# Kernel tuning notes

Measured on AMD Instinct MI355X. Metric: run time of the kernel, lower is better.

Reference implementation:

```python
"""Hybrid decoder block (Hymba-style parallel head groups) with adaLN conditioning.

One residual layer:
  x <- x + gate_mix(c) * W_out[ concat( DilatedAttn(h), mLSTM(h) ) ],  h = adaLN(RMSNorm(x); c)
  x <- x + gate_ffn(c) * SwiGLU( adaLN(RMSNorm(x); c) )
The mixing width D_MODEL is split into two head groups fed by ONE combined input projection:
  * dilated sliding-window attention (LongNet mixture of (window, dilation) patterns), NoPE, QK-norm
  * mLSTM matrix memory (xLSTM), chunkwise-parallel with running-max stabiliser
Inputs:  x (BATCH, SEQ, D_MODEL) float32, c (BATCH, D_MODEL) float32, layer parameters stacked over DEPTH.
Output:  (BATCH, SEQ, D_MODEL).
"""
import jax, jax.numpy as jnp
from jax import lax
import numpy as np

D_MODEL = 1024
BATCH = 2
SEQ = 8192
DEPTH = 1

ATTN_WIDTH = D_MODEL // 2
ATTN_HEAD_DIM = 64
N_ATTN_HEADS = ATTN_WIDTH // ATTN_HEAD_DIM
MLSTM_WIDTH = D_MODEL - ATTN_WIDTH
N_MLSTM_HEADS = 4
MLSTM_HEAD_DIM = MLSTM_WIDTH // N_MLSTM_HEADS
MLSTM_CHUNK = 64
CONV_WIDTH = 4
DILATED_PATTERNS = ((128, 1), (512, 4), (2048, 16))
ATTN_BLOCK = 128
ATTN_SCALE = ATTN_HEAD_DIM ** -0.5
D_FF = ((8 * D_MODEL // 3 + 255) // 256) * 256
N_MOD = 6
RMS_EPS = 1e-6
IN_SPLITS = (ATTN_WIDTH, ATTN_WIDTH, ATTN_WIDTH,
             MLSTM_WIDTH, MLSTM_WIDTH, MLSTM_WIDTH,
             MLSTM_WIDTH,
             N_MLSTM_HEADS, N_MLSTM_HEADS)
IN_COLS = sum(IN_SPLITS)


def rms_norm(x, g):
    xf = x.astype(jnp.float32)
    y = xf * lax.rsqrt(jnp.mean(xf * xf, axis=-1, keepdims=True) + RMS_EPS)
    return (y * g.astype(jnp.float32)).astype(x.dtype)


def modulate(h, shift, scale):
    return h * (1 + scale[:, None, :]) + shift[:, None, :]


def causal_short_conv(x, w, b):
    S = x.shape[1]
    xp = jnp.pad(x, ((0, 0), (CONV_WIDTH - 1, 0), (0, 0)))
    y = b
    for j in range(CONV_WIDTH):
        y = y + xp[:, j:j + S] * w[j]
    return y


def dilated_branch(q, k, v, window, dilation):
    """Query t attends to t - j*dilation, j = 0..window//dilation (causal).
    Keys are gathered by stride: positions with equal residue t mod dilation form a
    subsequence on which the pattern is a banded window of window//dilation + 1 keys.
    q,k,v: (B,S,H,Dh). Returns normalised output (B,S,H,Dh) and log-sum-exp (B,S,H)."""
    B, S, H, Dh = q.shape
    n_back = window // dilation
    assert n_back <= ATTN_BLOCK and S % dilation == 0
    L = S // dilation
    nb = -(-L // ATTN_BLOCK)
    Lp = nb * ATTN_BLOCK

    def to_sub(t):
        t = t.reshape(B, L, dilation, H, Dh).transpose(0, 2, 1, 3, 4)
        t = jnp.pad(t, ((0, 0), (0, 0), (0, Lp - L), (0, 0), (0, 0)))
        return t.reshape(B, dilation, nb, ATTN_BLOCK, H, Dh)

    def with_prev(t):
        prev = jnp.pad(t, ((0, 0), (0, 0), (1, 0), (0, 0), (0, 0), (0, 0)))[:, :, :-1]
        return jnp.concatenate([prev, t], axis=3)

    qb = to_sub(q)
    kb = with_prev(to_sub(k))
    vb = with_prev(to_sub(v))
    s = jnp.einsum('brnqhd,brnkhd->brnhqk', qb, kb).astype(jnp.float32)
    qi = jnp.arange(ATTN_BLOCK)[:, None] + ATTN_BLOCK
    kj = jnp.arange(2 * ATTN_BLOCK)[None, :]
    rel = qi - kj
    band = (rel >= 0) & (rel <= n_back)
    valid = band[None] & ((jnp.arange(nb)[:, None, None] > 0) | (kj[None] >= ATTN_BLOCK))
    s = jnp.where(valid[None, None, :, None], s, -jnp.inf)
    lse = jax.nn.logsumexp(s, axis=-1)
    p = jnp.exp(s - lse[..., None])
    o = jnp.einsum('brnhqk,brnkhd->brnqhd', p.astype(v.dtype), vb)
    o = o.reshape(B, dilation, Lp, H, Dh)[:, :, :L]
    o = o.transpose(0, 2, 1, 3, 4).reshape(B, S, H, Dh)
    lse = lse.transpose(0, 1, 2, 4, 3).reshape(B, dilation, Lp, H)[:, :, :L]
    lse = lse.transpose(0, 2, 1, 3).reshape(B, S, H)
    return o, lse


def dilated_attention(q, k, v):
    """LongNet mixture: every head evaluates all (window, dilation) patterns; outputs are
    combined weighted by their softmax denominators (softmax over per-pattern lse)."""
    outs, lses = [], []
    for window, dilation in DILATED_PATTERNS:
        o, lse = dilated_branch(q, k, v, window, dilation)
        outs.append(o)
        lses.append(lse)
    w = jax.nn.softmax(jnp.stack(lses, axis=0), axis=0)
    return jnp.einsum('pbsh,pbshd->bshd', w.astype(v.dtype), jnp.stack(outs, axis=0))


def mlstm_chunkwise(q, k, v, log_i, log_f):
    """Stabilised mLSTM, chunkwise-parallel.
    q,k,v (B,NH,S,D) float32; log_i (exponential input gate pre-activation) and
    log_f (log sigmoid forget gate) (B,NH,S). Returns h_tilde = C_t q_t / max(|n_t.q_t|, 1)."""
    B, NH, S, D = q.shape
    L = MLSTM_CHUNK
    NC = S // L
    k = k * (D ** -0.5)

    def to_chunks(t):
        return jnp.moveaxis(t.reshape(B, NH, NC, L, *t.shape[3:]), 2, 0)

    xs = (to_chunks(q), to_chunks(k), to_chunks(v), to_chunks(log_i), to_chunks(log_f))
    causal = jnp.tril(jnp.ones((L, L), dtype=bool))

    def step(carry, inp):
        C, n, m = carry
        qc, kc, vc, ic, fc = inp
        b = jnp.cumsum(fc, axis=-1)
        log_d = b[..., :, None] - b[..., None, :] + ic[..., None, :]
        log_d = jnp.where(causal, log_d, -jnp.inf)
        m_inter = b + m[..., None]
        m_t = jnp.maximum(m_inter, jnp.max(log_d, axis=-1))
        d_mat = jnp.exp(log_d - m_t[..., None])
        inter = jnp.exp(m_inter - m_t)
        s_qk = jnp.einsum('bhtd,bhsd->bhts', qc, kc) * d_mat
        num = inter[..., None] * jnp.einsum('bhtd,bhde->bhte', qc, C) + jnp.einsum('bhts,bhse->bhte', s_qk, vc)
        nq = inter * jnp.einsum('bhtd,bhd->bht', qc, n) + jnp.sum(s_qk, axis=-1)
        h = num / jnp.maximum(jnp.abs(nq), jnp.exp(-m_t))[..., None]
        b_last = b[..., -1]
        w_log = b_last[..., None] - b + ic
        m_new = jnp.maximum(b_last + m, jnp.max(w_log, axis=-1))
        w = jnp.exp(w_log - m_new[..., None])
        decay = jnp.exp(b_last + m - m_new)
        C_new = decay[..., None, None] * C + jnp.einsum('bhs,bhsd,bhse->bhde', w, kc, vc)
        n_new = decay[..., None] * n + jnp.einsum('bhs,bhsd->bhd', w, kc)
        return (C_new, n_new, m_new), h

    init = (jnp.zeros((B, NH, D, D), jnp.float32),
            jnp.zeros((B, NH, D), jnp.float32),
            jnp.zeros((B, NH), jnp.float32))
    _, h = lax.scan(step, init, xs)
    return jnp.moveaxis(h, 0, 2).reshape(B, NH, S, D)


def token_mixer(h, w_in, w_conv, b_conv, b_igate, b_fgate, q_norm_g, k_norm_g, mlstm_norm_g, w_out):
    B, S, _ = h.shape
    xin = h @ w_in
    cuts = list(np.cumsum(IN_SPLITS)[:-1])
    qa, ka, va, qm, km, vm, og, ig, fg = jnp.split(xin, cuts, axis=-1)
    qa = rms_norm(qa.reshape(B, S, N_ATTN_HEADS, ATTN_HEAD_DIM), q_norm_g) * ATTN_SCALE
    ka = rms_norm(ka.reshape(B, S, N_ATTN_HEADS, ATTN_HEAD_DIM), k_norm_g)
    va = va.reshape(B, S, N_ATTN_HEADS, ATTN_HEAD_DIM)
    attn = dilated_attention(qa, ka, va).reshape(B, S, ATTN_WIDTH)
    qkm = jax.nn.silu(causal_short_conv(jnp.concatenate([qm, km], axis=-1), w_conv, b_conv))
    qm, km = jnp.split(qkm, 2, axis=-1)

    def heads(t):
        return t.reshape(B, S, N_MLSTM_HEADS, MLSTM_HEAD_DIM).transpose(0, 2, 1, 3).astype(jnp.float32)

    log_i = (ig + b_igate).astype(jnp.float32).transpose(0, 2, 1)
    log_f = jax.nn.log_sigmoid((fg + b_fgate).astype(jnp.float32)).transpose(0, 2, 1)
    hm = mlstm_chunkwise(heads(qm), heads(km), heads(vm), log_i, log_f)
    hm = hm.transpose(0, 2, 1, 3).astype(h.dtype)
    hm = rms_norm(hm, mlstm_norm_g.reshape(N_MLSTM_HEADS, MLSTM_HEAD_DIM)).reshape(B, S, MLSTM_WIDTH)
    hm = jax.nn.sigmoid(og) * hm
    return jnp.concatenate([attn, hm], axis=-1) @ w_out


def swiglu(h, w_gate, w_up, w_down):
    return (jax.nn.silu(h @ w_gate) * (h @ w_up)) @ w_down


def setup_inputs(seed: int = 0) -> dict:
    key = jax.random.key(seed)
    ks = jax.random.split(key, 20)
    f32 = jnp.float32
    D = D_MODEL

    def nrm(k, shape, scale):
        return jax.random.normal(k, shape, f32) * scale

    b_ada = nrm(ks[15], (DEPTH, N_MOD * D), 0.02)
    gate_cols = jnp.zeros((N_MOD, D), f32).at[2].set(1.0).at[5].set(1.0).reshape(-1)
    b_ada = b_ada + gate_cols
    f_bias = jnp.linspace(3.0, 6.0, N_MLSTM_HEADS, dtype=f32)[None, :]
    return {
        "x": nrm(ks[0], (BATCH, SEQ, D), 1.0),
        "c": nrm(ks[1], (BATCH, D), 1.0),
        "g_mix": 1.0 + nrm(ks[2], (DEPTH, D), 0.02),
        "w_in": nrm(ks[3], (DEPTH, D, IN_COLS), D ** -0.5),
        "w_conv": nrm(ks[4], (DEPTH, CONV_WIDTH, 2 * MLSTM_WIDTH), CONV_WIDTH ** -0.5),
        "b_conv": nrm(ks[5], (DEPTH, 2 * MLSTM_WIDTH), 0.02),
        "b_igate": nrm(ks[6], (DEPTH, N_MLSTM_HEADS), 0.1),
        "b_fgate": f_bias + nrm(ks[7], (DEPTH, N_MLSTM_HEADS), 0.1),
        "q_norm_g": 1.0 + nrm(ks[8], (DEPTH, ATTN_HEAD_DIM), 0.02),
        "k_norm_g": 1.0 + nrm(ks[9], (DEPTH, ATTN_HEAD_DIM), 0.02),
        "mlstm_norm_g": 1.0 + nrm(ks[10], (DEPTH, MLSTM_WIDTH), 0.02),
        "w_out": nrm(ks[11], (DEPTH, D, D), D ** -0.5),
        "g_ffn": 1.0 + nrm(ks[12], (DEPTH, D), 0.02),
        "w_gate": nrm(ks[13], (DEPTH, D, D_FF), D ** -0.5),
        "w_up": nrm(ks[14], (DEPTH, D, D_FF), D ** -0.5),
        "w_down": nrm(ks[16], (DEPTH, D_FF, D), D_FF ** -0.5),
        "w_ada": nrm(ks[17], (DEPTH, D, N_MOD * D), 0.1 * D ** -0.5),
        "b_ada": b_ada,
    }


def reference(x, c, g_mix, w_in, w_conv, b_conv, b_igate, b_fgate, q_norm_g, k_norm_g,
              mlstm_norm_g, w_out, g_ffn, w_gate, w_up, w_down, w_ada, b_ada):
    for l in range(DEPTH):
        mod = jax.nn.silu(c) @ w_ada[l] + b_ada[l]
        sh_m, sc_m, gt_m, sh_f, sc_f, gt_f = jnp.split(mod, N_MOD, axis=-1)
        h = modulate(rms_norm(x, g_mix[l]), sh_m, sc_m)
        y = token_mixer(h, w_in[l], w_conv[l], b_conv[l], b_igate[l], b_fgate[l],
                        q_norm_g[l], k_norm_g[l], mlstm_norm_g[l], w_out[l])
        x = x + gt_m[:, None, :] * y
        h = modulate(rms_norm(x, g_ffn[l]), sh_f, sc_f)
        x = x + gt_f[:, None, :] * swiglu(h, w_gate[l], w_up[l], w_down[l])
    return x
```

## Files before the change

kernel.hip:

```cpp
#include <hip/hip_runtime.h>
#include <cstdio>
#include <cstdint>

namespace pg8 {
#define PG8_LAS __attribute__((address_space(3)))
typedef unsigned short bf16_t;
typedef short bf16x8 __attribute__((ext_vector_type(8)));
typedef float f32x4 __attribute__((ext_vector_type(4)));
typedef unsigned u32x4 __attribute__((ext_vector_type(4)));
constexpr int BM = 256, BK = 64, HALF = 128, HTB = HALF * BK * 2  , STAGE_BYTES = 8 * HTB, NXCD = 8, WGM = 8;

__host__ __device__ __forceinline__ int lds_byte(int r, int c) { const int st = (r >> 4) * 2 + (c >> 5), rr = r & 15, cc = c & 31, ob = rr * 64 + cc * 2; return st * 1024 + (ob ^ (((ob >> 9) & 1) << 5)); }
__host__ __device__ __forceinline__ void stage_rc(int b, int& R, int& C) { const int st = b / 1024, sb = b % 1024, swz = sb ^ (((sb >> 9) & 1) << 5); R = (st >> 1) * 16 + swz / 64; C = (st & 1) * 32 + (swz % 64) / 2; }
__host__ __device__ __forceinline__ int perm32(int rho) { const int n = rho >> 4, i = rho & 15; return 8 * (i >> 2) + 4 * n + (i & 3); }

struct Unit { int pm, pn, half; };
struct Gemm { const bf16_t* A; const bf16_t* Bt; int M, N, K; };

struct StaticOrder {
    int nM, nN, nwg, G, c; bool half_tail;
    __host__ __device__ void init(int M, int N, int G_, int c_, bool half_tail_ = false) { nM = M / BM; nN = N / BM; nwg = nM * nN; G = G_; c = c_; half_tail = half_tail_ && (nwg % G_) * 2 == G_; }
    __host__ __device__ bool next(int i, Unit& u) const {
        long L = (long)i * G + c; u.half = -1;
        if (half_tail && L >= (long)(nwg / G) * G) { if (i > nwg / G) return false; L = (long)(nwg / G) * G + (c >> 1); u.half = c & 1; }
        if (L >= nwg) return false;
        int wgid = (int)L; { const int q = nwg / NXCD, r = nwg % NXCD, xcd = wgid % NXCD, off = wgid / NXCD; wgid = (xcd < r ? xcd * (q + 1) : r * (q + 1) + (xcd - r) * q) + off; }
        const int nig = WGM * nN, gid = wgid / nig, fm = gid * WGM, gsz = (nM - fm) < WGM ? (nM - fm) : WGM;
        u.pm = fm + ((wgid % nig) % gsz); u.pn = (wgid % nig) / gsz; return true;
    }
    __device__ __forceinline__ void a_ready(const Unit&) const {}
    __device__ __forceinline__ void done(const Unit&) const {}
};

__device__ __forceinline__ unsigned cvt_pk_bf16(float lo, float hi) { unsigned r; asm volatile("v_cvt_pk_bf16_f32 %0, %1, %2" : "=v"(r) : "v"(lo), "v"(hi)); return r; }
typedef float f32x2 __attribute__((ext_vector_type(2)));
struct EpiBf16 {
    static constexpr bool PERM = true, AFTER_DRAIN = false;
    bf16_t* O; int ldc; unsigned obytes;
    __device__ __forceinline__ void operator()(const f32x4 (&acc)[2][2][4][2], const Unit& u, int wr, int wc, int fr, int fq) const {
        const int row0 = u.pm * BM + wr * 64 + fr; const int col0 = u.pn * BM + wc * 32 + 8 * fq;
        const __amdgpu_buffer_rsrc_t rs = __builtin_amdgcn_make_buffer_rsrc(O, 0, obytes, 0x00020000);
#pragma unroll
        for (int ai = 0; ai < 2; ++ai)
#pragma unroll
            for (int m = 0; m < 4; ++m) { const unsigned voff = (unsigned)(((size_t)(row0 + ai * HALF + m * 16) * ldc + col0) * 2);
#pragma unroll
                for (int bj = 0; bj < 2; ++bj) { const f32x4 v0 = acc[ai][bj][m][0], v1 = acc[ai][bj][m][1];
                    u32x4 w; w.x = cvt_pk_bf16(v0[0], v0[1]); w.y = cvt_pk_bf16(v0[2], v0[3]); w.z = cvt_pk_bf16(v1[0], v1[1]); w.w = cvt_pk_bf16(v1[2], v1[3]);
                    __builtin_amdgcn_raw_buffer_store_b128(w, rs, voff + bj * HALF * 2, 0, 16); } }
    }
};
__device__ __forceinline__ float silu_f(float x) { return x * __builtin_amdgcn_rcpf(1.0f + __builtin_amdgcn_exp2f(-1.44269504089f * x)); }
struct EpiSwiGLU {
    static constexpr bool PERM = true, AFTER_DRAIN = false;
    bf16_t* O; int ldc; unsigned obytes;
    __device__ __forceinline__ void operator()(const f32x4 (&acc)[2][2][4][2], const Unit& u, int wr, int wc, int fr, int fq) const {
        const int row0 = u.pm * BM + (u.half > 0 ? HALF : 0) + wr * 64 + fr; const int col0 = u.pn * HALF + wc * 32 + 8 * fq;
        const __amdgpu_buffer_rsrc_t rs = __builtin_amdgcn_make_buffer_rsrc(O, 0, obytes, 0x00020000);
#pragma unroll
        for (int ai = 0; ai < 2; ++ai) { if (ai == 1 && u.half >= 0) break;
#pragma unroll
            for (int m = 0; m < 4; ++m) { const unsigned voff = (unsigned)(((size_t)(row0 + ai * HALF + m * 16) * ldc + col0) * 2);
                const f32x4 g0 = acc[ai][0][m][0], g1 = acc[ai][0][m][1], u0 = acc[ai][1][m][0], u1 = acc[ai][1][m][1];
                u32x4 w; w.x = cvt_pk_bf16(silu_f(g0[0]) * u0[0], silu_f(g0[1]) * u0[1]); w.y = cvt_pk_bf16(silu_f(g0[2]) * u0[2], silu_f(g0[3]) * u0[3]);
                w.z = cvt_pk_bf16(silu_f(g1[0]) * u1[0], silu_f(g1[1]) * u1[1]); w.w = cvt_pk_bf16(silu_f(g1[2]) * u1[2], silu_f(g1[3]) * u1[3]);
                __builtin_amdgcn_raw_buffer_store_b128(w, rs, voff, 0, 16); } }
    }
};
template <class Epi, class Sched, bool ALIGN_EPI = false, bool SP2 = false>
__device__ __forceinline__ void gemm_phase(PG8_LAS unsigned char* lds, const Gemm g, const Sched& S, const Epi& E) {
    const int tid = threadIdx.x, wid = __builtin_amdgcn_readfirstlane(tid >> 6), lane = tid & 63, wr = wid >> 2, wc = wid & 3, fr = lane & 15, fq = lane >> 4;
    const int K = g.K, nt = K / BK;
    unsigned voffA[2], voffB[2];
#pragma unroll
    for (int i = 0; i < 2; ++i) { int R, C; stage_rc(tid * 16 + i * 8192, R, C); const int Rb = Epi::PERM ? ((R & ~31) + perm32(R & 31)) : R;
        voffA[i] = (unsigned)(R * K + C) * 2u; voffB[i] = (unsigned)(Rb * K + C) * 2u; }
    const size_t kstep = (size_t)(BK * 2);
    const size_t hstep = (size_t)HALF * K * 2;
    const size_t tstep = 2 * hstep;
    const unsigned ldsw = (unsigned)wid * 1024u;
    const int aoff = lds_byte(wr * 64 + fr, fq * 8), boff = lds_byte(wc * 32 + fr, fq * 8);
#define PG8_SA(b, h) (((b) * 2 + (h)) * HTB)
#define PG8_SB(b, h) ((4 + (b) * 2 + (h)) * HTB)
#define PG8_STAGE(bufoff, gbase, voff) do { _Pragma("unroll") for (int _i = 0; _i < 2; ++_i) \
        __builtin_amdgcn_global_load_lds((const unsigned*)((const char*)(gbase) + (voff)[_i]), (PG8_LAS unsigned*)(lds + (bufoff) + ldsw + _i * 8192), 16, 0, 0); } while (0)
#define PG8_LDA(dst, b, h) do { _Pragma("unroll") for (int m = 0; m < 4; ++m) _Pragma("unroll") for (int k = 0; k < 2; ++k) dst[m][k] = *(const PG8_LAS bf16x8*)(lds + PG8_SA(b, h) + aoff + m * 2048 + k * 1024); } while (0)
#define PG8_LDB(dst, b, h) do { _Pragma("unroll") for (int n = 0; n < 2; ++n) _Pragma("unroll") for (int k = 0; k < 2; ++k) dst[n][k] = *(const PG8_LAS bf16x8*)(lds + PG8_SB(b, h) + boff + n * 2048 + k * 1024); } while (0)
#define PG8_MMA(ai, bj, At, Bt) do { __builtin_amdgcn_s_setprio(1); _Pragma("unroll") for (int m = 0; m < 4; ++m) _Pragma("unroll") for (int n = 0; n < 2; ++n) _Pragma("unroll") for (int k = 0; k < 2; ++k) \
        acc[ai][bj][m][n] = __builtin_amdgcn_mfma_f32_16x16x32_bf16(Bt[n][k], At[m][k], acc[ai][bj][m][n], 0, 0, 0); __builtin_amdgcn_s_setprio(0); } while (0)
#define PG8_WAIT_V(n) asm volatile("s_waitcnt vmcnt(" #n ")" ::: "memory")
#define PG8_WAIT_L(n) asm volatile("s_waitcnt lgkmcnt(" #n ")" ::: "memory")
#define PG8_BAR __builtin_amdgcn_s_barrier()
#define PG8_SCHED __builtin_amdgcn_sched_barrier(0)
    Unit cur, nxt; int ui = 0;
    if (!S.next(0, cur)) return;
    f32x4 acc[2][2][4][2];
#pragma unroll
    for (int a = 0; a < 2; ++a)
#pragma unroll
        for (int b = 0; b < 2; ++b)
#pragma unroll
            for (int m = 0; m < 4; ++m)
#pragma unroll
                for (int n = 0; n < 2; ++n) acc[a][b][m][n] = (f32x4){0.f, 0.f, 0.f, 0.f};
    bf16x8 At[4][2], B0[2][2], B1[2][2];
    const char* cA = (const char*)g.A + (size_t)cur.pm * tstep + (cur.half > 0 ? hstep : 0); const char* cB = (const char*)g.Bt + (size_t)cur.pn * tstep;
    size_t hsAc = cur.half >= 0 ? 0 : hstep;
    S.a_ready(cur);
    if constexpr (SP2) {
        PG8_STAGE(PG8_SB(0, 0), cB, voffB); PG8_STAGE(PG8_SB(0, 1), cB + hstep, voffB); PG8_STAGE(PG8_SA(0, 0), cA, voffA); PG8_STAGE(PG8_SA(0, 1), cA + hsAc, voffA);
        if (wr == 1) PG8_BAR;
        PG8_WAIT_V(2); PG8_BAR;
        PG8_STAGE(PG8_SB(1, 0), cB + kstep, voffB); PG8_STAGE(PG8_SA(1, 0), cA + kstep, voffA); PG8_STAGE(PG8_SB(1, 1), cB + hstep + kstep, voffB);
        PG8_WAIT_V(6); PG8_BAR;
    } else {
        PG8_STAGE(PG8_SB(0, 0), cB, voffB); PG8_STAGE(PG8_SA(0, 0), cA, voffA); PG8_STAGE(PG8_SB(0, 1), cB + hstep, voffB); PG8_STAGE(PG8_SA(0, 1), cA + hstep, voffA);
        if (wr == 1) PG8_BAR;
        PG8_WAIT_V(4); PG8_BAR;
        PG8_STAGE(PG8_SB(1, 0), cB + kstep, voffB); PG8_STAGE(PG8_SA(1, 0), cA + kstep, voffA); PG8_STAGE(PG8_SB(1, 1), cB + hstep + kstep, voffB);
        PG8_WAIT_V(6); PG8_BAR;
    }
    for (;;) {
        const bool has_next = S.next(ui + 1, nxt);
        const char* nA = has_next ? (const char*)g.A + (size_t)nxt.pm * tstep + (nxt.half > 0 ? hstep : 0) : cA; const char* nB = has_next ? (const char*)g.Bt + (size_t)nxt.pn * tstep : cB;
        const size_t hsAn = has_next ? (nxt.half >= 0 ? 0 : hstep) : hsAc; const bool full = cur.half < 0;
        for (int t = 0; t < nt; t += 2) {
            const bool last = (t == nt - 2);
            const char* a1 = cA + (size_t)(t + 1) * kstep;
            const char* a2 = last ? nA : cA + (size_t)(t + 2) * kstep; const char* b2 = last ? nB : cB + (size_t)(t + 2) * kstep;
            const char* a3 = a2 + kstep; const char* b3 = b2 + kstep;
            if (last && has_next) S.a_ready(nxt);
            if constexpr (SP2) {
            PG8_LDB(B0, 0, 0); PG8_LDB(B1, 0, 1); PG8_SCHED; PG8_LDA(At, 0, 0); PG8_STAGE(PG8_SA(1, 1), a1 + hsAc, voffA);
            PG8_WAIT_V(8); PG8_WAIT_L(0); PG8_BAR; PG8_MMA(0, 0, At, B0); PG8_MMA(0, 1, At, B1); PG8_BAR; PG8_SCHED;
            PG8_LDA(At, 0, 1); PG8_STAGE(PG8_SB(0, 0), b2, voffB); PG8_STAGE(PG8_SB(0, 1), b2 + hstep, voffB); PG8_STAGE(PG8_SA(0, 0), a2, voffA);
            PG8_WAIT_V(8); PG8_WAIT_L(0); PG8_BAR; if (full) { PG8_MMA(1, 0, At, B0); PG8_MMA(1, 1, At, B1); } PG8_BAR; PG8_SCHED;
            PG8_LDB(B0, 1, 0); PG8_LDB(B1, 1, 1); PG8_SCHED; PG8_LDA(At, 1, 0); PG8_STAGE(PG8_SA(0, 1), a2 + (last ? hsAn : hsAc), voffA);
            PG8_WAIT_V(8); PG8_WAIT_L(0); PG8_BAR; PG8_MMA(0, 0, At, B0); PG8_MMA(0, 1, At, B1); PG8_BAR; PG8_SCHED;
            PG8_LDA(At, 1, 1); PG8_STAGE(PG8_SB(1, 0), b3, voffB); PG8_STAGE(PG8_SB(1, 1), b3 + hstep, voffB); PG8_STAGE(PG8_SA(1, 0), a3, voffA);
            PG8_WAIT_V(8); PG8_WAIT_L(0); PG8_BAR; if (full) { PG8_MMA(1, 0, At, B0); PG8_MMA(1, 1, At, B1); } PG8_BAR; PG8_SCHED;
            } else {
            PG8_LDB(B0, 0, 0); PG8_SCHED; PG8_LDA(At, 0, 0); PG8_STAGE(PG8_SA(1, 1), a1 + hstep, voffA);
            PG8_WAIT_L(8); PG8_BAR; PG8_WAIT_L(0); PG8_MMA(0, 0, At, B0); PG8_BAR; PG8_SCHED;
            PG8_LDB(B1, 0, 1); PG8_STAGE(PG8_SB(0, 0), b2, voffB);
            PG8_BAR; PG8_WAIT_L(0); PG8_MMA(0, 1, At, B1); PG8_BAR;
            PG8_LDA(At, 0, 1); PG8_STAGE(PG8_SA(0, 0), a2, voffA);
            PG8_BAR; PG8_WAIT_L(0); PG8_MMA(1, 0, At, B0); PG8_BAR; PG8_SCHED;
            PG8_STAGE(PG8_SB(0, 1), b2 + hstep, voffB);
            PG8_WAIT_V(6); PG8_BAR; PG8_MMA(1, 1, At, B1); PG8_BAR;
            PG8_LDB(B0, 1, 0); PG8_SCHED; PG8_LDA(At, 1, 0); PG8_STAGE(PG8_SA(0, 1), a2 + hstep, voffA);
            PG8_WAIT_L(8); PG8_BAR; PG8_WAIT_L(0); PG8_MMA(0, 0, At, B0); PG8_BAR; PG8_SCHED;
            PG8_LDB(B1, 1, 1); PG8_STAGE(PG8_SB(1, 0), b3, voffB);
            PG8_BAR; PG8_WAIT_L(0); PG8_MMA(0, 1, At, B1); PG8_BAR;
            PG8_LDA(At, 1, 1); PG8_STAGE(PG8_SA(1, 0), a3, voffA);
            PG8_BAR; PG8_WAIT_L(0); PG8_MMA(1, 0, At, B0); PG8_BAR; PG8_SCHED;
            PG8_STAGE(PG8_SB(1, 1), b3 + hstep, voffB);
            PG8_WAIT_V(6); PG8_BAR; PG8_MMA(1, 1, At, B1); PG8_BAR;
            }
        }
        if constexpr (ALIGN_EPI) { if (wr == 0) PG8_BAR; }
        if constexpr (!Epi::AFTER_DRAIN) { E(acc, cur, wr, wc, fr, fq); S.done(cur); }
        if (!has_next) break;
#pragma unroll
        for (int a = 0; a < 2; ++a)
#pragma unroll
            for (int b = 0; b < 2; ++b)
#pragma unroll
                for (int m = 0; m < 4; ++m)
#pragma unroll
                    for (int n = 0; n < 2; ++n) acc[a][b][m][n] = (f32x4){0.f, 0.f, 0.f, 0.f};
        cur = nxt; cA = nA; cB = nB; hsAc = hsAn; ++ui;
        if constexpr (ALIGN_EPI) { if (wr == 1) PG8_BAR; }
    }
    PG8_WAIT_V(0);
    if constexpr (!ALIGN_EPI) { if (wr == 0) PG8_BAR; }
    PG8_BAR;
    if constexpr (Epi::AFTER_DRAIN) { E.fused(acc, cur, wr, wc, fr, fq, lds, wid, lane); S.done(cur); }
#undef PG8_SA
#undef PG8_SB
#undef PG8_STAGE
#undef PG8_LDA
#undef PG8_LDB
#undef PG8_MMA
#undef PG8_WAIT_V
#undef PG8_WAIT_L
#undef PG8_BAR
#undef PG8_SCHED
}
}

constexpr int NWAVES = 8;
constexpr int BATCH = 2, SEQ = 8192, D = 1024, M = BATCH * SEQ;
constexpr int INC = 3592, NIN = 3584, FF = 2816, NGU = 2 * FF, NMOD = 6 * D;
constexpr int C_QA = 0, C_KA = 512, C_VA = 1024, C_QM = 1536, C_KM = 2048, C_VM = 2560, C_OG = 3072;
constexpr float RMS_EPS = 1e-6f;
constexpr size_t MiB = 1u << 20;
constexpr size_t WS_CTL = 0, CTL_ZERO_BYTES = 32 * 1024;
constexpr size_t WS_MOD = 1 * MiB;
constexpr size_t WS_GATES = 1 * MiB + 512 * 1024;
constexpr size_t WS_WIN = 2 * MiB, WS_WOUT = 9 * MiB, WS_WGU = 11 * MiB, WS_WDN = 22 * MiB;
constexpr size_t WS_STC = 28 * MiB, WS_STN = 44 * MiB, WS_STS = 44 * MiB + 512 * 1024;
constexpr size_t WS_XN = 48 * MiB;
constexpr size_t WS_CAT = 80 * MiB;
constexpr size_t WS_XIN = 112 * MiB;
constexpr size_t WS_H = 112 * MiB;
constexpr size_t WS_X1B = 200 * MiB;
constexpr size_t WS_AUX = 232 * MiB;
constexpr size_t WS_END = 256 * MiB;
static_assert(WS_WDN + (size_t)D * FF * 2 <= WS_STC && WS_XIN + (size_t)M * NIN * 2 <= 224 * MiB && WS_H + (size_t)M * FF * 2 <= WS_X1B && WS_X1B + (size_t)M * D * 2 <= WS_AUX, "ws map");
constexpr int CW_TMO = 0, CW_CODE = 1, CW_READY = 32, CW_MODCNT = 64, CW_BAR = 4096;
constexpr unsigned CW_MAGIC = 0x600DF00Du;
constexpr int RING_OFF = 0, RING_BYTES = 131072;
constexpr int LDSCTL_OFF = 147456, MISC_OFF = LDSCTL_OFF + 320;
constexpr int LDS_BYTES = LDSCTL_OFF + 4096;
#define GAS __attribute__((address_space(1)))
#define LAS __attribute__((address_space(3)))
typedef unsigned short bf16;
typedef unsigned v4u __attribute__((ext_vector_type(4)));
typedef unsigned v2u __attribute__((ext_vector_type(2)));
typedef float f32x4 __attribute__((ext_vector_type(4)));
typedef short bf16x8 __attribute__((ext_vector_type(8)));
typedef GAS unsigned gu32;
#define RLX_AGENT __ATOMIC_RELAXED, __HIP_MEMORY_SCOPE_AGENT
#define LDS_WAIT() asm volatile("s_waitcnt lgkmcnt(0)" ::: "memory")
#define VM_WAIT() asm volatile("s_waitcnt vmcnt(0)" ::: "memory")
#define WG_BAR() do { asm volatile("s_waitcnt lgkmcnt(0)" ::: "memory"); __builtin_amdgcn_s_barrier(); asm volatile("" ::: "memory"); } while (0)
typedef __bf16 bf16n2 __attribute__((ext_vector_type(2)));
__device__ __forceinline__ unsigned f2bf(float f) { return (unsigned)__builtin_bit_cast(unsigned short, (__bf16)f); }
__device__ __forceinline__ unsigned pk2(float lo, float hi) { const bf16n2 v = {(__bf16)lo, (__bf16)hi}; return __builtin_bit_cast(unsigned, v); }
typedef short s16x4 __attribute__((ext_vector_type(4)));
__device__ __forceinline__ v2u lds_tr16(const LAS unsigned char* p) { return __builtin_bit_cast(v2u, __builtin_amdgcn_ds_read_tr16_b64_v4i16((LAS s16x4*)p)); }
__device__ __forceinline__ void st16_wt(void* base, unsigned nbytes, size_t byte_off, v4u v) {
    const __amdgpu_buffer_rsrc_t rs = __builtin_amdgcn_make_buffer_rsrc(base, 0, (int)nbytes, 0x00020000);
    __builtin_amdgcn_raw_buffer_store_b128(v, rs, (unsigned)byte_off, 0, 16);
}
__device__ __forceinline__ float bf2f(unsigned short u) { return __builtin_bit_cast(float, (unsigned)u << 16); }
__device__ __forceinline__ float bflo(unsigned w) { return __builtin_bit_cast(float, w << 16); }
__device__ __forceinline__ float bfhi(unsigned w) { return __builtin_bit_cast(float, w & 0xffff0000u); }
typedef unsigned u32x2_t __attribute__((ext_vector_type(2)));
template <int CTRL> __device__ __forceinline__ float dppf(float v) { return __builtin_bit_cast(float, __builtin_amdgcn_update_dpp(0, __builtin_bit_cast(int, v), CTRL, 0xF, 0xF, true)); }
template <int CTRL> __device__ __forceinline__ float dppf_old(float old, float v) { return __builtin_bit_cast(float, __builtin_amdgcn_update_dpp(__builtin_bit_cast(int, old), __builtin_bit_cast(int, v), CTRL, 0xF, 0xF, false)); }
constexpr int DPP_X1 = 0xB1, DPP_X2 = 0x4E, DPP_HMIR = 0x141, DPP_MIR = 0x140, DPP_ROR8 = 0x128;
__device__ __forceinline__ float sum_x16(float v) { const unsigned b = __builtin_bit_cast(unsigned, v); const u32x2_t r = __builtin_amdgcn_permlane16_swap(b, b, false, false); const unsigned a0 = r[0], a1 = r[1]; return __builtin_bit_cast(float, a0) + __builtin_bit_cast(float, a1); }
__device__ __forceinline__ float sum_x32(float v) { const unsigned b = __builtin_bit_cast(unsigned, v); const u32x2_t r = __builtin_amdgcn_permlane32_swap(b, b, false, false); const unsigned a0 = r[0], a1 = r[1]; return __builtin_bit_cast(float, a0) + __builtin_bit_cast(float, a1); }
__device__ __forceinline__ float max_x16(float v) { const unsigned b = __builtin_bit_cast(unsigned, v); const u32x2_t r = __builtin_amdgcn_permlane16_swap(b, b, false, false); const unsigned a0 = r[0], a1 = r[1]; return fmaxf(__builtin_bit_cast(float, a0), __builtin_bit_cast(float, a1)); }
__device__ __forceinline__ float max_x32(float v) { const unsigned b = __builtin_bit_cast(unsigned, v); const u32x2_t r = __builtin_amdgcn_permlane32_swap(b, b, false, false); const unsigned a0 = r[0], a1 = r[1]; return fmaxf(__builtin_bit_cast(float, a0), __builtin_bit_cast(float, a1)); }
__device__ __forceinline__ float shfl_x16(float v, int lane) { const unsigned b = __builtin_bit_cast(unsigned, v); const u32x2_t r = __builtin_amdgcn_permlane16_swap(b, b, false, false); const unsigned a0 = r[0], a1 = r[1]; return __builtin_bit_cast(float, (lane & 16) ? a0 : a1); }
__device__ __forceinline__ float shfl_x32(float v, int lane) { const unsigned b = __builtin_bit_cast(unsigned, v); const u32x2_t r = __builtin_amdgcn_permlane32_swap(b, b, false, false); const unsigned a0 = r[0], a1 = r[1]; return __builtin_bit_cast(float, (lane & 32) ? a0 : a1); }
__device__ __forceinline__ float grp8_sum(float v) { v += dppf<DPP_X1>(v); v += dppf<DPP_X2>(v); v += dppf<DPP_HMIR>(v); return v; }
__device__ __forceinline__ float grp16_sum(float v) { v = grp8_sum(v); v += dppf<DPP_MIR>(v); return v; }
__device__ __forceinline__ float wave_sum(float v) { v = grp16_sum(v); v = sum_x16(v); return sum_x32(v); }
__device__ __forceinline__ float lane_bcast(float v, int l) { return __builtin_bit_cast(float, __builtin_amdgcn_readlane(__builtin_bit_cast(int, v), l)); }
__device__ __forceinline__ float wave_scan_sum(float v, int lane) {
    v += dppf<0x111>(v); v += dppf<0x112>(v); v += dppf<0x114>(v); v += dppf<0x118>(v);
    const float s0 = lane_bcast(v, 15), s1 = lane_bcast(v, 31), s2 = lane_bcast(v, 47); const int row = lane >> 4;
    return v + (row == 0 ? 0.f : row == 1 ? s0 : row == 2 ? s0 + s1 : (s0 + s1) + s2);
}
__device__ __forceinline__ float wave_scan_max(float v, int lane) {
    const float ninf = -INFINITY;
    v = fmaxf(v, dppf_old<0x111>(ninf, v)); v = fmaxf(v, dppf_old<0x112>(ninf, v)); v = fmaxf(v, dppf_old<0x114>(ninf, v)); v = fmaxf(v, dppf_old<0x118>(ninf, v));
    const float s0 = lane_bcast(v, 15), s1 = lane_bcast(v, 31), s2 = lane_bcast(v, 47); const int row = lane >> 4;
    return fmaxf(v, row == 0 ? ninf : row == 1 ? s0 : row == 2 ? fmaxf(s0, s1) : fmaxf(fmaxf(s0, s1), s2));
}
__device__ __forceinline__ float silu(float x) { return x / (1.0f + __expf(-x)); }
__device__ __forceinline__ float sigmoidf_(float x) { return 1.0f / (1.0f + __expf(-x)); }
__device__ __forceinline__ float log_sigmoid(float z) { return fminf(z, 0.f) - log1pf(__expf(-fabsf(z))); }

#define XB_TMO      128
#define XB_XCNT(j)  (256  + 64 * (j))
#define XB_XSUB(j)  (1280 + 64 * (j))
#define XB_XGEN(j)  (2304 + 64 * (j))
#define XB_TOP      3328
#define XB_TOPGEN   3392
#define XCD_BAR_WORDS 3456
#define XB_SPIN_CAP (1u << 18)

__device__ __forceinline__ unsigned xb_ld(unsigned* p)              { return __hip_atomic_load(p, __ATOMIC_RELAXED, __HIP_MEMORY_SCOPE_AGENT); }
__device__ __forceinline__ unsigned xb_add(unsigned* p, unsigned v) { return __hip_atomic_fetch_add(p, v, __ATOMIC_RELAXED, __HIP_MEMORY_SCOPE_AGENT); }
__device__ __forceinline__ unsigned xb_xcc_id() { return (unsigned)__builtin_amdgcn_s_getreg((3 << 11) | 20) & 0xFu; }
#define XB_SPIN(cond, bar) do { unsigned _sp = 0; while (cond) { __builtin_amdgcn_s_sleep(1); \
    if ((++_sp & 255u) == 0u) { if (xb_ld(&(bar)[XB_TMO])) break; if (_sp > XB_SPIN_CAP) { atomicAdd(&(bar)[XB_TMO], 1u); break; } } } } while (0)

struct XcdBarrier {
    unsigned* bar; unsigned x;
    volatile LAS unsigned* st;
};

__device__ __forceinline__ XcdBarrier xcd_barrier_post(unsigned* bar, volatile LAS unsigned* st) {
    XcdBarrier b; b.bar = bar; b.x = xb_xcc_id(); b.st = st;
    if (threadIdx.x == 0) (void)xb_add(&bar[XB_XCNT(b.x)], 1u);
    return b;
}
__device__ __forceinline__ void xcd_barrier_complete(unsigned* bar, unsigned x, unsigned& nloc, unsigned& nx) {
    const unsigned G = gridDim.x * gridDim.y * gridDim.z;
    unsigned sum, cnt, mine, sp = 0u;
    for (;;) {
        sum = 0u; cnt = 0u; mine = 0u;
#pragma unroll
        for (unsigned j = 0; j < 16; ++j) { const unsigned c = xb_ld(&bar[XB_XCNT(j)]); sum += c; cnt += (c > 0u) ? 1u : 0u; mine = (j == x) ? c : mine; }
        if (sum == G) break;
        __builtin_amdgcn_s_sleep(1);
        if ((++sp & 255u) == 0u) { if (xb_ld(&bar[XB_TMO])) break; if (sp > XB_SPIN_CAP) { atomicAdd(&bar[XB_TMO], 1u); break; } }
    }
    nloc = mine > 0u ? mine : 1u; nx = cnt > 0u ? cnt : 1u;
}

template <int MODE = 0>
__device__ __forceinline__ void xcd_barrier(const XcdBarrier& b) {
    asm volatile("s_waitcnt vmcnt(0)" ::: "memory");
    __syncthreads();
    if (threadIdx.x < 64) {
        unsigned* bar = b.bar; const int lane = (int)threadIdx.x;
        unsigned gen = 0u;
        if (lane == 0) {
            __builtin_amdgcn_s_waitcnt(0);
            unsigned nloc = b.st[0], nx = b.st[1];
            if (nloc == 0u) { xcd_barrier_complete(bar, b.x, nloc, nx); unsigned mask = 0u;
#pragma unroll
                for (unsigned j = 0; j < 16; ++j) mask |= (xb_ld(&bar[XB_XCNT(j)]) > 0u ? 1u : 0u) << j;
                b.st[0] = nloc; b.st[1] = nx; b.st[2] = mask; }
            const unsigned old = xb_add(&bar[XB_XSUB(b.x)], 1u);
            gen = old / nloc;
            if (old + 1u == (gen + 1u) * nloc) {
                if (!(MODE & 1)) __builtin_amdgcn_fence(__ATOMIC_RELEASE, "agent");
                asm volatile("s_waitcnt vmcnt(0)" ::: "memory");
                xb_add(&bar[XB_XGEN(b.x)], 1u);
            }
        }
        gen = (unsigned)__builtin_amdgcn_readfirstlane((int)gen);
        const bool watch = lane < 16 && ((b.st[2] >> (lane & 15)) & 1u) != 0u;
        unsigned sp = 0u;
        for (;;) {
            const bool ok = !watch || xb_ld(&bar[XB_XGEN(lane & 15)]) > gen;
            if (__all(ok)) break;
            __builtin_amdgcn_s_sleep(4);
            if ((++sp & 255u) == 0u) { if (__builtin_amdgcn_readfirstlane((int)xb_ld(&bar[XB_TMO])) != 0) break; if (sp > XB_SPIN_CAP) { if (lane == 0) atomicAdd(&bar[XB_TMO], 1u); break; } }
        }
        if (!(MODE & 2)) __builtin_amdgcn_fence(__ATOMIC_ACQUIRE, "agent");
        asm volatile("s_waitcnt vmcnt(0)" ::: "memory");
    }
    __syncthreads();
}
struct Frame {
    LAS unsigned char* lds; volatile LAS unsigned* MISC; gu32* ctl;
    int tid, lane, wave, vcu, G;
    const float *x, *c, *g_mix, *w_in, *w_conv, *b_conv, *b_ig, *b_fg, *qn_g, *kn_g, *mn_g, *w_out, *g_ffn, *w_gate, *w_up, *w_down, *w_ada, *b_ada;
    float* out; unsigned char* ws;
};

template <int MODE>
__device__ __forceinline__ void p0_transpose_item(const float* W, int K, int ldw, int nblk, bf16* WT, unsigned wt_bytes, LAS float* scr, int item, int lane) {
    const int kb = item / nblk, nb = item % nblk, k0 = 64 * kb, n0 = 32 * nb;
    float tv[32];
#pragma unroll
    for (int i = 0; i < 32; ++i) tv[i] = __builtin_nontemporal_load(W + (size_t)(k0 + 2 * i + (lane >> 5)) * ldw + n0 + (lane & 31));
#pragma unroll
    for (int i = 0; i < 32; ++i) scr[(2 * i + (lane >> 5)) * 33 + (lane & 31)] = tv[i];
    LDS_WAIT(); asm volatile("" ::: "memory");
    const int c = lane & 7;
#pragma unroll
    for (int j = 0; j < 4; ++j) { const int n = (lane >> 3) + 8 * j; const LAS float* s = scr + (8 * c) * 33 + n;
        v4u o; o.x = pk2(s[0 * 33], s[1 * 33]); o.y = pk2(s[2 * 33], s[3 * 33]); o.z = pk2(s[4 * 33], s[5 * 33]); o.w = pk2(s[6 * 33], s[7 * 33]);
        int row = n0 + n; if (MODE) row = ((row >> 7) << 8) + (row & 127) + (MODE == 2 ? 128 : 0);
        st16_wt(WT, wt_bytes, ((size_t)row * K + k0 + 8 * c) * 2, o); }
    LDS_WAIT(); asm volatile("" ::: "memory");
}
__device__ __forceinline__ void p0_prologue(Frame& F) {
    {
        LAS float* red = (LAS float*)(F.lds + RING_OFF);
        float* mod = (float*)(F.ws + WS_MOD);
        for (int cg = blockIdx.x; cg < 256; cg += F.G) {
            const int n0 = 24 * cg;
            float acc[2][24];
#pragma unroll
            for (int i = 0; i < 24; ++i) { acc[0][i] = 0.f; acc[1][i] = 0.f; }
            for (int k = F.tid; k < D; k += NWAVES * 64) {
                const float s0 = silu(F.c[k]), s1 = silu(F.c[D + k]);
                const f32x4* wr = (const f32x4*)(F.w_ada + (size_t)k * NMOD + n0);
#pragma unroll
                for (int i = 0; i < 6; ++i) { const f32x4 w = __builtin_nontemporal_load(wr + i);
#pragma unroll
                    for (int e = 0; e < 4; ++e) { acc[0][4 * i + e] += s0 * w[e]; acc[1][4 * i + e] += s1 * w[e]; } }
            }
#pragma unroll
            for (int i = 0; i < 24; ++i) { acc[0][i] = wave_sum(acc[0][i]); acc[1][i] = wave_sum(acc[1][i]); }
            if (F.lane == 0) {
#pragma unroll
                for (int i = 0; i < 24; ++i) { red[F.wave * 48 + i] = acc[0][i]; red[F.wave * 48 + 24 + i] = acc[1][i]; } }
            __syncthreads();
            if (F.tid < 48) { float s = 0.f;
#pragma unroll
                for (int w = 0; w < NWAVES; ++w) s += red[w * 48 + F.tid];
                const int b = F.tid / 24, n = n0 + F.tid % 24; mod[b * NMOD + n] = s + F.b_ada[n]; }
            __syncthreads();
        }
    }
}
__device__ __forceinline__ void p0_mod_wide(Frame& F, int j) {
    LAS float* red = (LAS float*)(F.lds + RING_OFF);
    LAS float* scl = (LAS float*)(F.lds + RING_OFF + 32768);
    float* mod = (float*)(F.ws + WS_MOD);
    for (int i = F.tid; i < 2 * D; i += NWAVES * 64) scl[i] = silu(F.c[i]);
    __syncthreads();
    const int t = F.tid, q = t % 12, r = t / 12;
    if (t < 504) {
        f32x4 a0 = (f32x4){0.f, 0.f, 0.f, 0.f}, a1 = a0;
        const float* wp = F.w_ada + 48 * j + 4 * q;
#pragma unroll 5
        for (int k = r; k < D; k += 42) { const f32x4 w = __builtin_nontemporal_load((const f32x4*)(wp + (size_t)k * NMOD)); a0 += w * scl[k]; a1 += w * scl[D + k]; }
        *(LAS f32x4*)(red + (r * 12 + q) * 8) = a0; *(LAS f32x4*)(red + (r * 12 + q) * 8 + 4) = a1;
    }
    __syncthreads();
    if (t < 96) { const int b = t / 48, col = t % 48, qq = col >> 2, e = col & 3; float s = 0.f;
        for (int rr = 0; rr < 42; ++rr) s += red[(rr * 12 + qq) * 8 + b * 4 + e];
        mod[b * NMOD + 48 * j + col] = s + F.b_ada[48 * j + col]; }
    __syncthreads();
}
__device__ __forceinline__ void p0_win_copy(Frame& F, int wg0, int nwg) {
    LAS float* scr = (LAS float*)(F.lds + RING_OFF + F.wave * 16384);
    if ((int)blockIdx.x < wg0 || (int)blockIdx.x >= wg0 + nwg) return;
    const int gw = ((int)blockIdx.x - wg0) * NWAVES + F.wave, NGW = nwg * NWAVES;
    constexpr int I_IN = (D / 64) * (NIN / 32);
    bf16* Win_t = (bf16*)(F.ws + WS_WIN);
    for (int it = gw; it < I_IN; it += NGW) p0_transpose_item<0>(F.w_in, D, INC, NIN / 32, Win_t, (unsigned)(NIN * D * 2), scr, it, F.lane);
}
__device__ __forceinline__ void p0_late_weights(Frame& F, int first) {
    LAS float* scr = (LAS float*)(F.lds + RING_OFF + F.wave * 16384);
    const int nwg = F.G - first; if ((int)blockIdx.x < first || nwg <= 0) return;
    const int gw = ((int)blockIdx.x - first) * NWAVES + F.wave, NGW = nwg * NWAVES;
    constexpr int I_OUT = (D / 64) * (D / 32), I_G = (D / 64) * (FF / 32), I_DN = (FF / 64) * (D / 32);
    constexpr int NITEMS = I_OUT + 2 * I_G + I_DN;
    bf16* Wout_t = (bf16*)(F.ws + WS_WOUT); bf16* Wgu_t = (bf16*)(F.ws + WS_WGU); bf16* Wdn_t = (bf16*)(F.ws + WS_WDN);
    for (int it = gw; it < NITEMS; it += NGW) {
        int r = it;
        if (r < I_OUT) { p0_transpose_item<0>(F.w_out, D, D, D / 32, Wout_t, (unsigned)(D * D * 2), scr, r, F.lane); continue; } r -= I_OUT;
        if (r < I_G) { p0_transpose_item<1>(F.w_gate, D, FF, FF / 32, Wgu_t, (unsigned)(NGU * D * 2), scr, r, F.lane); continue; } r -= I_G;
        if (r < I_G) { p0_transpose_item<2>(F.w_up, D, FF, FF / 32, Wgu_t, (unsigned)(NGU * D * 2), scr, r, F.lane); continue; } r -= I_G;
        p0_transpose_item<0>(F.w_down, FF, D, D / 32, Wdn_t, (unsigned)(D * FF * 2), scr, r, F.lane);
    }
}
template <bool GATES, bool SRCB16 = false>
__device__ __forceinline__ void norm_rows(Frame& F, const float* src, const float* g, const float* mshift, const float* mscale, bf16* XN, float* gates) {
    LAS float* gwl = (LAS float*)(F.lds + RING_OFF);
    if (GATES) {
        for (int i = F.tid; i < 8 * D; i += NWAVES * 64) { const int k = i >> 3, j = i & 7; gwl[j * D + k] = F.w_in[(size_t)k * INC + NIN + j]; }
        __syncthreads();
    }
    const int gw = F.vcu * NWAVES + F.wave, NGW = F.G * NWAVES;
    f32x4 gs[4], sh[4]; int bcur = -1;
    for (int m = gw; m < M; m += 2 * NGW) {
        const int m2 = m + NGW; const bool has2 = m2 < M;
        f32x4 v[4], v2[4];
        if (SRCB16) {
            const GAS v2u* xr = (const GAS v2u*)((const bf16*)src + (size_t)m * D) + F.lane; const GAS v2u* xr2 = (const GAS v2u*)((const bf16*)src + (size_t)(has2 ? m2 : m) * D) + F.lane;
#pragma unroll
            for (int j = 0; j < 4; ++j) { const v2u a = xr[64 * j], b2 = xr2[64 * j]; v[j] = (f32x4){bflo(a.x), bfhi(a.x), bflo(a.y), bfhi(a.y)}; v2[j] = (f32x4){bflo(b2.x), bfhi(b2.x), bflo(b2.y), bfhi(b2.y)}; }
        } else {
            const GAS f32x4* xr = (const GAS f32x4*)(src + (size_t)m * D) + F.lane; const GAS f32x4* xr2 = (const GAS f32x4*)(src + (size_t)(has2 ? m2 : m) * D) + F.lane;
#pragma unroll
            for (int j = 0; j < 4; ++j) { v[j] = __builtin_nontemporal_load(xr + 64 * j); v2[j] = __builtin_nontemporal_load(xr2 + 64 * j); }
        }
#pragma unroll 1
        for (int half = 0; half < 2; ++half) {
            if (half == 1 && !has2) break;
            const int mm = half ? m2 : m; const int b = mm / SEQ;
            if (b != bcur) { bcur = b;
#pragma unroll
                for (int j = 0; j < 4; ++j) { const int k0 = 256 * j + 4 * F.lane; gs[j] = *(const f32x4*)(g + k0) * (*(const f32x4*)(mscale + (size_t)b * NMOD + k0) + 1.0f); sh[j] = *(const f32x4*)(mshift + (size_t)b * NMOD + k0); } }
            float ss = 0.f;
#pragma unroll
            for (int j = 0; j < 4; ++j) { if (half) v[j] = v2[j]; ss += (v[j].x * v[j].x + v[j].y * v[j].y) + (v[j].z * v[j].z + v[j].w * v[j].w); }
            const float rstd = 1.0f / sqrtf(wave_sum(ss) * (1.f / D) + RMS_EPS);
            float ga[8];
#pragma unroll
            for (int c = 0; c < 8; ++c) ga[c] = 0.f;
            GAS unsigned long long* o8 = (GAS unsigned long long*)(XN + (size_t)mm * D) + F.lane;
#pragma unroll
            for (int j = 0; j < 4; ++j) {
                const int k0 = 256 * j + 4 * F.lane;
                const f32x4 h = (v[j] * rstd) * gs[j] + sh[j];
                o8[64 * j] = (unsigned long long)pk2(h.x, h.y) | ((unsigned long long)pk2(h.z, h.w) << 32);
                if (GATES) {
#pragma unroll
                    for (int c = 0; c < 8; ++c) { const f32x4 w4 = *(const LAS f32x4*)(gwl + c * D + k0); ga[c] += (h.x * w4.x + h.y * w4.y) + (h.z * w4.z + h.w * w4.w); }
                }
            }
            if (GATES) {
                const bool up = F.lane & 32, b4 = F.lane & 16, b3 = F.lane & 8;
                float k4[4], k2[2];
#pragma unroll
                for (int i = 0; i < 4; ++i) { const float snd = up ? ga[i] : ga[4 + i]; k4[i] = (up ? ga[4 + i] : ga[i]) + shfl_x32(snd, F.lane); }
#pragma unroll
                for (int i = 0; i < 2; ++i) { const float snd = b4 ? k4[i] : k4[2 + i]; k2[i] = (b4 ? k4[2 + i] : k4[i]) + shfl_x16(snd, F.lane); }
                float gv = (b3 ? k2[1] : k2[0]) + dppf<DPP_ROR8>(b3 ? k2[0] : k2[1]);
                gv = grp8_sum(gv);
                if ((F.lane & 7) == 0) { const int c = 4 * (F.lane >> 5) + 2 * ((F.lane >> 4) & 1) + ((F.lane >> 3) & 1);
                    gates[(size_t)mm * 8 + c] = c < 4 ? gv + F.b_ig[c] : log_sigmoid(gv + F.b_fg[c - 4]); }
            }
        }
    }
}
namespace pg8 {
struct EpiResToB16 {
    static constexpr bool PERM = true, AFTER_DRAIN = false;
    const float* base; bf16_t* out; int ldc; const float* gate; int gate_stride; int rows_per_batch; size_t out_bytes;
    __device__ __forceinline__ void operator()(const f32x4 (&acc)[2][2][4][2], const Unit& u, int wr, int wc, int fr, int fq) const {
        const int col0 = u.pn * BM + wc * 32 + 8 * fq; const int b = (u.pm * BM) / rows_per_batch;
        f32x4 gv[2][2];
#pragma unroll
        for (int bj = 0; bj < 2; ++bj)
#pragma unroll
            for (int n = 0; n < 2; ++n) gv[bj][n] = *(const f32x4*)(gate + (size_t)b * gate_stride + col0 + bj * HALF + n * 4);
#pragma unroll
        for (int ai = 0; ai < 2; ++ai)
#pragma unroll
            for (int m = 0; m < 4; ++m) { const size_t off = (size_t)(u.pm * BM + ai * HALF + wr * 64 + m * 16 + fr) * ldc + col0;
#pragma unroll
                for (int bj = 0; bj < 2; ++bj) { const f32x4 b0 = __builtin_nontemporal_load((const f32x4*)(base + off + bj * HALF)), b1 = __builtin_nontemporal_load((const f32x4*)(base + off + bj * HALF + 4));
                    const f32x4 o0 = b0 + gv[bj][0] * acc[ai][bj][m][0], o1 = b1 + gv[bj][1] * acc[ai][bj][m][1];
                    u32x4 w; w.x = cvt_pk_bf16(o0[0], o0[1]); w.y = cvt_pk_bf16(o0[2], o0[3]); w.z = cvt_pk_bf16(o1[0], o1[1]); w.w = cvt_pk_bf16(o1[2], o1[3]);
                    st16_wt(out, (unsigned)out_bytes, (off + bj * HALF) * 2, __builtin_bit_cast(v4u, w)); } }
    }
};
struct EpiResFromB16 {
    static constexpr bool PERM = true, AFTER_DRAIN = false;
    const bf16_t* base; float* out; int ldc; const float* gate; int gate_stride; int rows_per_batch;
    __device__ __forceinline__ void operator()(const f32x4 (&acc)[2][2][4][2], const Unit& u, int wr, int wc, int fr, int fq) const {
        const int col0 = u.pn * BM + wc * 32 + 8 * fq; const int b = (u.pm * BM) / rows_per_batch;
        f32x4 gv[2][2];
#pragma unroll
        for (int bj = 0; bj < 2; ++bj)
#pragma unroll
            for (int n = 0; n < 2; ++n) gv[bj][n] = *(const f32x4*)(gate + (size_t)b * gate_stride + col0 + bj * HALF + n * 4);
#pragma unroll
        for (int ai = 0; ai < 2; ++ai)
#pragma unroll
            for (int m = 0; m < 4; ++m) { const size_t off = (size_t)(u.pm * BM + ai * HALF + wr * 64 + m * 16 + fr) * ldc + col0;
#pragma unroll
                for (int bj = 0; bj < 2; ++bj) { const u32x4 bw = __builtin_nontemporal_load((const u32x4*)(base + off + bj * HALF));
                    const f32x4 b0 = (f32x4){bflo(bw.x), bfhi(bw.x), bflo(bw.y), bfhi(bw.y)}, b1 = (f32x4){bflo(bw.z), bfhi(bw.z), bflo(bw.w), bfhi(bw.w)};
                    __builtin_nontemporal_store(b0 + gv[bj][0] * acc[ai][bj][m][0], (f32x4*)(out + off + bj * HALF)); __builtin_nontemporal_store(b1 + gv[bj][1] * acc[ai][bj][m][1], (f32x4*)(out + off + bj * HALF + 4)); } }
    }
};
}
constexpr int AT_KROWS = 256, AT_KSTR = 144  , AT_VSTR = 144  ;
constexpr int AT_VT_OFF = AT_KROWS * AT_KSTR, AT_BUF = AT_VT_OFF + AT_KROWS * AT_VSTR;
constexpr int AT_RK_OFF = LDSCTL_OFF + 1024;
static_assert(2 * AT_BUF <= LDSCTL_OFF && AT_RK_OFF + 2 * AT_KROWS * 4 <= LDS_BYTES, "attention LDS double buffer");
constexpr int AT_UNITS = 3 * 16 * 64;
struct AtUnit { int p, b, h, r, rho, i0; };
__device__ __forceinline__ AtUnit at_decode(int u) { AtUnit U; U.p = u >> 10; const int bh = (u >> 6) & 15, cb = u & 63; U.b = bh >> 3; U.h = bh & 7;
    const int sh = 2 * U.p; U.r = 1 << sh; const int nbc = 64 >> sh; U.rho = cb / nbc; U.i0 = 128 * (cb % nbc); return U; }
__device__ __forceinline__ void at_prefetch(const Frame& F, const bf16* XIN, int u, v4u (&pk)[4], v4u (&pv)[4], v4u (&pq)[2]) {
    const AtUnit U = at_decode(u); const int w = F.wave, fr = F.lane & 15, g = F.lane >> 4;
    const int kr0 = F.tid >> 3, c = F.tid & 7;
    const bf16* row0 = XIN + ((long)U.b * SEQ + (long)(U.i0 - 128 + kr0) * U.r + U.rho) * NIN + U.h * 64 + 8 * c;
    const long step = (long)64 * U.r * NIN;
#pragma unroll
    for (int it = 0; it < 4; ++it) { pk[it] = (v4u){0u, 0u, 0u, 0u}; pv[it] = (v4u){0u, 0u, 0u, 0u};
        if (U.i0 - 128 + kr0 + 64 * it >= 0) { pk[it] = *(const v4u*)(row0 + it * step + C_KA); pv[it] = *(const v4u*)(row0 + it * step + C_VA); } }
    const bf16* qrow = XIN + ((size_t)U.b * SEQ + (size_t)(U.i0 + 16 * w + fr) * U.r + U.rho) * NIN + C_QA + U.h * 64 + 8 * g;
    pq[0] = *(const v4u*)qrow; pq[1] = *(const v4u*)(qrow + 32);
}
struct AtCarry { bf16x8 qf[2]; };
template <bool CMB>
__device__ __forceinline__ void at_stage(const Frame& F, const bf16* OP, const float* LSE, int u, int buf, const v4u (&pk)[4], const v4u (&pv)[4], const v4u (&pq)[2], const float (&gqk)[16], AtCarry& C) {
    LAS unsigned char* KL = F.lds + RING_OFF + buf * AT_BUF; LAS unsigned char* VL = KL + AT_VT_OFF; LAS float* RK = (LAS float*)(F.lds + AT_RK_OFF) + buf * AT_KROWS;
    const int lane = F.lane, w = F.wave, fr = lane & 15, g = lane >> 4;
    const AtUnit U = at_decode(u);
#pragma unroll
    for (int it = 0; it < 4; ++it) { const int kr = (F.tid >> 3) + 64 * it, c = F.tid & 7;
        const v4u kv = pk[it];
        float ss = 0.f;
#pragma unroll
        for (int e = 0; e < 4; ++e) { const unsigned ke = kv[e]; const bf16n2 k2 = __builtin_bit_cast(bf16n2, ke);     ss = __builtin_amdgcn_fdot2_f32_bf16(k2, k2, ss, false); }
        ss = grp8_sum(ss);
        *(LAS v4u*)(KL + kr * AT_KSTR + c * 16) = kv;
        *(LAS v4u*)(VL + kr * AT_VSTR + c * 16) = pv[it];
        if (c == 0) RK[kr] = __builtin_amdgcn_rsqf(ss * (1.f / 64) + RMS_EPS); }
    {
        float qv[16]; float ss = 0.f;
#pragma unroll
        for (int ks = 0; ks < 2; ++ks)
#pragma unroll
            for (int e = 0; e < 4; ++e) { qv[8 * ks + 2 * e] = bflo(pq[ks][e]); qv[8 * ks + 2 * e + 1] = bfhi(pq[ks][e]); }
#pragma unroll
        for (int i = 0; i < 16; ++i) ss += qv[i] * qv[i];
        ss = sum_x32(sum_x16(ss));
        const float rq = (0.125f * 1.44269504089f) * __builtin_amdgcn_rsqf(ss * (1.f / 64) + RMS_EPS);
#pragma unroll
        for (int ks = 0; ks < 2; ++ks) { v4u o;
#pragma unroll
            for (int e = 0; e < 4; ++e) o[e] = pk2(qv[8 * ks + 2 * e] * rq * gqk[8 * ks + 2 * e], qv[8 * ks + 2 * e + 1] * rq * gqk[8 * ks + 2 * e + 1]);
            C.qf[ks] = __builtin_bit_cast(bf16x8, o); }
    }
}
template <bool CMB>
__device__ __forceinline__ void at_compute(const Frame& F, bf16* OP, float* LSE, bf16* CAT, int u, int buf, const AtCarry& C) {
    const LAS unsigned char* KL = F.lds + RING_OFF + buf * AT_BUF; const LAS unsigned char* VL = KL + AT_VT_OFF; const LAS float* RK = (const LAS float*)(F.lds + AT_RK_OFF) + buf * AT_KROWS;
    const int lane = F.lane, w = F.wave, fr = lane & 15, g = lane >> 4;
    const AtUnit U = at_decode(u);
    const size_t mq = (size_t)U.b * SEQ + (size_t)(U.i0 + 16 * w + fr) * U.r + U.rho;
    v2u co[2][4]; float cl[2];
    if (CMB) {
#pragma unroll
        for (int q = 0; q < 2; ++q) { cl[q] = LSE[((size_t)(q + 1) * M + mq) * 8 + U.h];
#pragma unroll
            for (int dt = 0; dt < 4; ++dt) co[q][dt] = *(const v2u*)(OP + ((size_t)(q + 1) * M + mq) * 512 + U.h * 64 + 16 * dt + 4 * g); } }
    f32x4 sacc[9];
#pragma unroll
    for (int kt = 0; kt < 9; ++kt) { sacc[kt] = (f32x4){0.f, 0.f, 0.f, 0.f};
#pragma unroll
        for (int ks = 0; ks < 2; ++ks) { const bf16x8 a = *(const LAS bf16x8*)(KL + (16 * w + 16 * kt + fr) * AT_KSTR + (32 * ks + 8 * g) * 2);
            sacc[kt] = __builtin_amdgcn_mfma_f32_16x16x32_bf16(a, C.qf[ks], sacc[kt], 0, 0, 0); }
        sacc[kt] = sacc[kt] * *(const LAS f32x4*)(RK + 16 * w + 16 * kt + 4 * g); }
#pragma unroll
    for (int rr = 0; rr < 4; ++rr) { if (fr > 4 * g + rr) sacc[0][rr] = -INFINITY; if (fr < 4 * g + rr) sacc[8][rr] = -INFINITY; }
    if (U.i0 == 0) {
#pragma unroll
        for (int kt = 0; kt < 9; ++kt)
#pragma unroll
            for (int rr = 0; rr < 4; ++rr) if (16 * w + 16 * kt + 4 * g + rr < 128) sacc[kt][rr] = -INFINITY;
    }
    float mx = -INFINITY;
#pragma unroll
    for (int kt = 0; kt < 9; ++kt) mx = fmaxf(mx, fmaxf(fmaxf(sacc[kt][0], sacc[kt][1]), fmaxf(sacc[kt][2], sacc[kt][3])));
    mx = max_x32(max_x16(mx));
    float lsum = 0.f;
#pragma unroll
    for (int kt = 0; kt < 9; ++kt)
#pragma unroll
        for (int rr = 0; rr < 4; ++rr) { const float pv_ = __builtin_amdgcn_exp2f(sacc[kt][rr] - mx); sacc[kt][rr] = pv_; lsum += pv_; }
    lsum = sum_x32(sum_x16(lsum));
    f32x4 oacc[4];
#pragma unroll
    for (int dt = 0; dt < 4; ++dt) oacc[dt] = (f32x4){0.f, 0.f, 0.f, 0.f};
    const LAS unsigned char* vbase = VL + (16 * w + 4 * g + (fr >> 2)) * AT_VSTR + (fr & 3) * 8;
#pragma unroll
    for (int pp = 0; pp < 5; ++pp) {
        v4u pb; pb.x = pk2(sacc[2 * pp][0], sacc[2 * pp][1]); pb.y = pk2(sacc[2 * pp][2], sacc[2 * pp][3]);
        if (pp < 4) { pb.z = pk2(sacc[2 * pp + 1][0], sacc[2 * pp + 1][1]); pb.w = pk2(sacc[2 * pp + 1][2], sacc[2 * pp + 1][3]); } else { pb.z = 0u; pb.w = 0u; }
        const bf16x8 bfrag = __builtin_bit_cast(bf16x8, pb);
#pragma unroll
        for (int dt = 0; dt < 4; ++dt) { const LAS unsigned char* vr = vbase + (32 * pp) * AT_VSTR + 32 * dt;
            const v2u lo = lds_tr16(vr); v2u hi = (v2u){0u, 0u}; if (pp < 4) hi = lds_tr16(vr + 16 * AT_VSTR);
            const v4u av = (v4u){lo.x, lo.y, hi.x, hi.y};
            oacc[dt] = __builtin_amdgcn_mfma_f32_16x16x32_bf16(__builtin_bit_cast(bf16x8, av), bfrag, oacc[dt], 0, 0, 0); }
    }
    const float inv = __builtin_amdgcn_rcpf(lsum);
    const float lse0 = (mx + __log2f(lsum)) * 0.69314718056f;
    if (CMB) {
        const float mm = fmaxf(lse0, fmaxf(cl[0], cl[1])); float e0 = __expf(lse0 - mm), e1 = __expf(cl[0] - mm), e2 = __expf(cl[1] - mm);
        const float is = __builtin_amdgcn_rcpf(e0 + e1 + e2); e0 *= is * inv; e1 *= is; e2 *= is;
        bf16* crow = CAT + mq * 1024 + U.h * 64 + 4 * g;
#pragma unroll
        for (int dt = 0; dt < 4; ++dt) { v2u o;
            o.x = pk2(e0 * oacc[dt][0] + e1 * bflo(co[0][dt].x) + e2 * bflo(co[1][dt].x), e0 * oacc[dt][1] + e1 * bfhi(co[0][dt].x) + e2 * bfhi(co[1][dt].x));
            o.y = pk2(e0 * oacc[dt][2] + e1 * bflo(co[0][dt].y) + e2 * bflo(co[1][dt].y), e0 * oacc[dt][3] + e1 * bfhi(co[0][dt].y) + e2 * bfhi(co[1][dt].y));
            *(v2u*)(crow + 16 * dt) = o; }
    } else {
        bf16* orow = OP + ((size_t)U.p * M + mq) * 512 + U.h * 64 + 4 * g;
#pragma unroll
        for (int dt = 0; dt < 4; ++dt) { v2u o; o.x = pk2(oacc[dt][0] * inv, oacc[dt][1] * inv); o.y = pk2(oacc[dt][2] * inv, oacc[dt][3] * inv); *(v2u*)(orow + 16 * dt) = o; }
        if (g == 0) LSE[((size_t)U.p * M + mq) * 8 + U.h] = lse0;
    }
}
template <bool CMB>
__device__ __forceinline__ void attn_phase(Frame& F, const bf16* XIN, bf16* OP, float* LSE, bf16* CAT, int ubeg, int uend) {
    const int g = F.lane >> 4;
    float gqk[16];
#pragma unroll
    for (int ks = 0; ks < 2; ++ks)
#pragma unroll
        for (int i = 0; i < 8; ++i) { const int d = 32 * ks + 8 * g + i; gqk[8 * ks + i] = F.qn_g[d] * F.kn_g[d]; }
    const int per = (uend - ubeg + F.G - 1) / F.G; const int u0 = ubeg + F.vcu * per; const int u1 = (u0 + per < uend) ? u0 + per : uend; const int n = u1 - u0;
    if (n <= 0) return;
    v4u pkA[4], pvA[4], pqA[2], pkB[4], pvB[4], pqB[2]; AtCarry cur, nxt;
    at_prefetch(F, XIN, u0, pkA, pvA, pqA);
    if (n > 1) at_prefetch(F, XIN, u0 + 1, pkB, pvB, pqB);
    at_stage<CMB>(F, OP, LSE, u0, 0, pkA, pvA, pqA, gqk, cur);
    if (n > 2) at_prefetch(F, XIN, u0 + 2, pkA, pvA, pqA);
    WG_BAR();
    for (int i = 0; i < n; i += 2) {
        if (i + 1 < n) { at_stage<CMB>(F, OP, LSE, u0 + i + 1, 1, pkB, pvB, pqB, gqk, nxt); if (i + 3 < n) at_prefetch(F, XIN, u0 + i + 3, pkB, pvB, pqB); }
        at_compute<CMB>(F, OP, LSE, CAT, u0 + i, 0, cur);
        WG_BAR();
        if (i + 1 < n) {
            if (i + 2 < n) { at_stage<CMB>(F, OP, LSE, u0 + i + 2, 0, pkA, pvA, pqA, gqk, cur); if (i + 4 < n) at_prefetch(F, XIN, u0 + i + 4, pkA, pvA, pqA); }
            at_compute<CMB>(F, OP, LSE, CAT, u0 + i + 1, 1, nxt);
            WG_BAR();
        }
    }
}
constexpr int ML_G = 32, ML_NC = 4, ML_UNITS = 8 * ML_G;
static_assert(ML_G * ML_NC * 64 == SEQ, "mLSTM grouping");
constexpr int ML_RS = 288;
constexpr int ML_QN = 0, ML_KN = 18432, ML_KWN = 36864, ML_VN = 55296, ML_SD = 73728, ML_F = 82944, ML_CW = 87552, ML_RAWQ = 92672, ML_RAWK = 110896;
constexpr int ML_RAWS = 272;
static_assert(ML_RAWK + 67 * ML_RAWS <= RING_BYTES, "mLSTM LDS map");
constexpr int MF_U = 0, MF_M = 64, MF_B = 128, MF_RS = 192, MF_QN = 448, MF_NV = 512, MF_HSS = 640;
constexpr float K_SCALE = 0.08838834764831845f;
__device__ __forceinline__ void conv8_lds(const LAS unsigned char* raw, const LAS float* cw, int s, int c, float (&y)[8]) {
    const f32x4 b0 = *(const LAS f32x4*)(cw + 4 * 128 + 8 * c), b1 = *(const LAS f32x4*)(cw + 4 * 128 + 8 * c + 4);
    y[0] = b0[0]; y[1] = b0[1]; y[2] = b0[2]; y[3] = b0[3]; y[4] = b1[0]; y[5] = b1[1]; y[6] = b1[2]; y[7] = b1[3];
#pragma unroll
    for (int j = 0; j < 4; ++j) { const v4u x = *(const LAS v4u*)(raw + (s + j) * ML_RAWS + c * 16);
        const f32x4 w0 = *(const LAS f32x4*)(cw + j * 128 + 8 * c), w1 = *(const LAS f32x4*)(cw + j * 128 + 8 * c + 4);
        y[0] += w0[0] * bflo(x[0]); y[1] += w0[1] * bfhi(x[0]); y[2] += w0[2] * bflo(x[1]); y[3] += w0[3] * bfhi(x[1]);
        y[4] += w1[0] * bflo(x[2]); y[5] += w1[1] * bfhi(x[2]); y[6] += w1[2] * bflo(x[3]); y[7] += w1[3] * bfhi(x[3]); }
#pragma unroll
    for (int i = 0; i < 8; ++i) y[i] = y[i] * __builtin_amdgcn_rcpf(1.0f + __builtin_amdgcn_exp2f(-1.44269504089f * y[i]));
}
constexpr int M2_HT = 87552, M2_HTS = 528;
constexpr int MF_INT = 192, MF_EMT = 256;
static_assert(M2_HT + 64 * M2_HTS <= RING_BYTES, "pass-2 LDS map");
__device__ __forceinline__ void mlstm_pass2(Frame& F, const bf16* XIN, const bf16* QKc, const float* gates, bf16* CAT) {
    LAS unsigned char* L = F.lds + RING_OFF; LAS float* LF = (LAS float*)(L + ML_F);
    float* STC = (float*)(F.ws + WS_STC); float* STN = (float*)(F.ws + WS_STN); float* STS = (float*)(F.ws + WS_STS);
    const int lane0 = F.lane, w = F.wave, tid0 = F.tid;
#define ML_OPAQUE() int lane = lane0, tid = tid0; asm volatile("" : "+v"(lane), "+v"(tid)); const int fr = lane & 15, g = lane >> 4; (void)fr; (void)g; (void)tid
    v4u rq[2], rk[2], rv[2], ro[2]; float glf, gli;
#define M2_PREFETCH(unit_, ck_) do { const int bh_ = (unit_) / ML_G, grp_ = (unit_) % ML_G; const int b_ = bh_ >> 2, hh_ = bh_ & 3; const int t0_ = (grp_ * ML_NC + (ck_)) * 64; \
        ML_OPAQUE(); \
        _Pragma("unroll") for (int j = 0; j < 2; ++j) { const int item = tid + NWAVES * 64 * j; const size_t mr = (size_t)b_ * SEQ + t0_ + (item >> 4); const int c = item & 15; \
            rq[j] = *(const v4u*)(QKc + mr * 1024 + hh_ * 128 + 8 * c); rk[j] = *(const v4u*)(QKc + mr * 1024 + 512 + hh_ * 128 + 8 * c); \
            rv[j] = *(const v4u*)(XIN + mr * NIN + C_VM + hh_ * 128 + 8 * c); ro[j] = *(const v4u*)(XIN + mr * NIN + C_OG + hh_ * 128 + 8 * c); } \
        glf = gates[((size_t)b_ * SEQ + t0_ + lane) * 8 + 4 + hh_]; gli = gates[((size_t)b_ * SEQ + t0_ + lane) * 8 + hh_]; } while (0)
    if (F.vcu < ML_UNITS) M2_PREFETCH(F.vcu, 0);
    for (int unit = F.vcu; unit < ML_UNITS; unit += F.G) {
        const int bh = unit / ML_G, grp = unit % ML_G; const int b = bh >> 2, hh = bh & 3;
        f32x4 accC[8], accN; float mrun; f32x4 gn[2];
        { ML_OPAQUE();
#pragma unroll
          for (int dt = 0; dt < 8; ++dt) accC[dt] = *(const f32x4*)(STC + (size_t)unit * 16384 + ((w * 8 + dt) * 64 + lane) * 4);
          accN = *(const f32x4*)(STN + unit * 128 + 16 * w + 4 * g);
          mrun = STS[unit * 4 + 2]; if (fr == 0) *(LAS f32x4*)(LF + MF_NV + 16 * w + 4 * g) = accN;
          gn[0] = *(const f32x4*)(F.mn_g + hh * 128 + 8 * (tid & 15)); gn[1] = *(const f32x4*)(F.mn_g + hh * 128 + 8 * (tid & 15) + 4); }
#pragma unroll 1
        for (int ck = 0; ck < ML_NC; ++ck) {
            const int t0 = (grp * ML_NC + ck) * 64; const size_t m0 = (size_t)b * SEQ + t0;
            float blast, Mlast, decay; v4u og2[2];
            { ML_OPAQUE();
            const float lf = glf, li = gli;
            const float bc = wave_scan_sum(lf, lane);
            const float u = li - bc;
            const float pm = wave_scan_max(u, lane);
            const float Mt = fmaxf(mrun, pm);
            blast = lane_bcast(bc, 63); Mlast = lane_bcast(Mt, 63);
            const float wv = __expf(u - Mlast); decay = __expf(mrun - Mlast);
            if (w == 0) { LF[MF_U + lane] = u; LF[MF_M + lane] = Mt; LF[MF_INT + lane] = __expf(mrun - Mt); LF[MF_EMT + lane] = __expf(-(bc + Mt)); }
#pragma unroll
            for (int j = 0; j < 2; ++j) { const int item = tid + NWAVES * 64 * j; const int s = item >> 4, c = item & 15;
                const float wsc = __shfl(wv, s);
                *(LAS v4u*)(L + ML_QN + s * ML_RS + c * 16) = rq[j]; *(LAS v4u*)(L + ML_KN + s * ML_RS + c * 16) = rk[j]; *(LAS v4u*)(L + ML_VN + s * ML_RS + c * 16) = rv[j];
                v4u ow;
#pragma unroll
                for (int e = 0; e < 4; ++e) ow[e] = pk2(bflo(rk[j][e]) * wsc, bfhi(rk[j][e]) * wsc);
                *(LAS v4u*)(L + ML_KWN + s * ML_RS + c * 16) = ow; og2[j] = ro[j]; }
            }
            if (ck + 1 < ML_NC) M2_PREFETCH(unit, ck + 1); else if (unit + F.G < ML_UNITS) M2_PREFETCH(unit + F.G, 0);
            WG_BAR();
            bf16x8 vfrag[2];
            { ML_OPAQUE();
#pragma unroll
            for (int ks = 0; ks < 2; ++ks) { const LAS unsigned char* vp = L + ML_VN + (32 * ks + 8 * g + (fr >> 2)) * ML_RS + (16 * w + 4 * (fr & 3)) * 2;
                const v2u lo = lds_tr16(vp), hi = lds_tr16(vp + 4 * ML_RS); vfrag[ks] = __builtin_bit_cast(bf16x8, (v4u){lo.x, lo.y, hi.x, hi.y}); } }
            { ML_OPAQUE(); const int ti = w >> 1; const int t = 16 * ti + fr; const float Mt_t = LF[MF_M + t];
#pragma unroll
              for (int q = 0; q < 2; ++q) { const int si = 2 * (w & 1) + q; f32x4 acc = (f32x4){0.f, 0.f, 0.f, 0.f};
#pragma unroll
                for (int ks = 0; ks < 4; ++ks) { const bf16x8 a = *(const LAS bf16x8*)(L + ML_KN + (16 * si + fr) * ML_RS + (32 * ks + 8 * g) * 2);
                    const bf16x8 bq = *(const LAS bf16x8*)(L + ML_QN + (16 * ti + fr) * ML_RS + (32 * ks + 8 * g) * 2);
                    acc = __builtin_amdgcn_mfma_f32_16x16x32_bf16(a, bq, acc, 0, 0, 0); }
                const f32x4 us = *(const LAS f32x4*)(LF + MF_U + 16 * si + 4 * g); float sd[4];
#pragma unroll
                for (int rr = 0; rr < 4; ++rr) { const int s = 16 * si + 4 * g + rr; sd[rr] = (s <= t) ? acc[rr] * __expf(us[rr] - Mt_t) : 0.f; }
                v2u o; o.x = pk2(sd[0], sd[1]); o.y = pk2(sd[2], sd[3]);
                *(LAS v2u*)(L + ML_SD + t * 144 + (16 * si + 4 * g) * 2) = o; } }
            WG_BAR();
            { ML_OPAQUE();
            f32x4 hacc[4], qacc[4], racc[4];
#pragma unroll
            for (int ti = 0; ti < 4; ++ti) { hacc[ti] = (f32x4){0.f, 0.f, 0.f, 0.f}; qacc[ti] = (f32x4){0.f, 0.f, 0.f, 0.f}; racc[ti] = (f32x4){0.f, 0.f, 0.f, 0.f}; }
            bf16x8 qfr[4][4]; f32x4 nv0[4], nv1[4];
#pragma unroll
            for (int ks = 0; ks < 4; ++ks) { nv0[ks] = *(const LAS f32x4*)(LF + MF_NV + 32 * ks + 4 * g); nv1[ks] = *(const LAS f32x4*)(LF + MF_NV + 32 * ks + 16 + 4 * g);
#pragma unroll
                for (int ti = 0; ti < 4; ++ti) { const LAS unsigned char* qp = L + ML_QN + (16 * ti + fr) * ML_RS + (32 * ks + 4 * g) * 2;
                    const v2u lo = *(const LAS v2u*)qp, hi = *(const LAS v2u*)(qp + 32); qfr[ks][ti] = __builtin_bit_cast(bf16x8, (v4u){lo.x, lo.y, hi.x, hi.y}); } }
#pragma unroll
            for (int ks = 0; ks < 4; ++ks) {
                v4u cb; cb.x = pk2(accC[2 * ks][0], accC[2 * ks][1]); cb.y = pk2(accC[2 * ks][2], accC[2 * ks][3]); cb.z = pk2(accC[2 * ks + 1][0], accC[2 * ks + 1][1]); cb.w = pk2(accC[2 * ks + 1][2], accC[2 * ks + 1][3]);
                const bf16x8 cfrag = __builtin_bit_cast(bf16x8, cb);
                v4u nb; nb.x = pk2(nv0[ks][0], nv0[ks][1]); nb.y = pk2(nv0[ks][2], nv0[ks][3]); nb.z = pk2(nv1[ks][0], nv1[ks][1]); nb.w = pk2(nv1[ks][2], nv1[ks][3]);
                const bf16x8 nfrag = __builtin_bit_cast(bf16x8, nb);
#pragma unroll
                for (int ti = 0; ti < 4; ++ti) {
                    hacc[ti] = __builtin_amdgcn_mfma_f32_16x16x32_bf16(qfr[ks][ti], cfrag, hacc[ti], 0, 0, 0);
                    qacc[ti] = __builtin_amdgcn_mfma_f32_16x16x32_bf16(qfr[ks][ti], nfrag, qacc[ti], 0, 0, 0); }
            }
            f32x4 inter[4];
#pragma unroll
            for (int ti = 0; ti < 4; ++ti) { inter[ti] = *(const LAS f32x4*)(LF + MF_INT + 16 * ti + 4 * g); hacc[ti] = hacc[ti] * inter[ti]; }
            const bf16x8 ones = __builtin_bit_cast(bf16x8, (v4u){0x3f803f80u, 0x3f803f80u, 0x3f803f80u, 0x3f803f80u});
            bf16x8 sdf[2][4];
#pragma unroll
            for (int ks = 0; ks < 2; ++ks)
#pragma unroll
                for (int ti = 0; ti < 4; ++ti) sdf[ks][ti] = *(const LAS bf16x8*)(L + ML_SD + (16 * ti + fr) * 144 + (32 * ks + 8 * g) * 2);
#pragma unroll
            for (int ks = 0; ks < 2; ++ks)
#pragma unroll
                for (int ti = 0; ti < 4; ++ti) {
                    hacc[ti] = __builtin_amdgcn_mfma_f32_16x16x32_bf16(sdf[ks][ti], vfrag[ks], hacc[ti], 0, 0, 0);
                    racc[ti] = __builtin_amdgcn_mfma_f32_16x16x32_bf16(sdf[ks][ti], ones, racc[ti], 0, 0, 0); }
#pragma unroll
            for (int ti = 0; ti < 4; ++ti) { const f32x4 emt = *(const LAS f32x4*)(LF + MF_EMT + 16 * ti + 4 * g);
#pragma unroll
                for (int rr = 0; rr < 4; ++rr) { const float den = fmaxf(fabsf(inter[ti][rr] * qacc[ti][rr] + racc[ti][rr]), emt[rr]);
                    *(LAS float*)(L + M2_HT + (16 * ti + 4 * g + rr) * M2_HTS + (16 * w + fr) * 4) = hacc[ti][rr] * __builtin_amdgcn_rcpf(den); } }
            const LAS unsigned char* kp = L + ML_KWN + (8 * g + (fr >> 2)) * ML_RS + 4 * (fr & 3) * 2;
#pragma unroll
            for (int dt = 0; dt < 8; ++dt) accC[dt] = accC[dt] * decay;
            accN = accN * decay;
#pragma unroll
            for (int ks = 0; ks < 2; ++ks) {
                v2u klo[9], khi[9];
#pragma unroll
                for (int dt = 0; dt < 8; ++dt) { klo[dt] = lds_tr16(kp + 32 * ks * ML_RS + 32 * dt); khi[dt] = lds_tr16(kp + (32 * ks + 4) * ML_RS + 32 * dt); }
                klo[8] = lds_tr16(kp + 32 * ks * ML_RS + 32 * w); khi[8] = lds_tr16(kp + (32 * ks + 4) * ML_RS + 32 * w);
#pragma unroll
                for (int dt = 0; dt < 8; ++dt) accC[dt] = __builtin_amdgcn_mfma_f32_16x16x32_bf16(__builtin_bit_cast(bf16x8, (v4u){klo[dt].x, klo[dt].y, khi[dt].x, khi[dt].y}), vfrag[ks], accC[dt], 0, 0, 0);
                accN = __builtin_amdgcn_mfma_f32_16x16x32_bf16(__builtin_bit_cast(bf16x8, (v4u){klo[8].x, klo[8].y, khi[8].x, khi[8].y}), ones, accN, 0, 0, 0);
            }
            if (fr == 0) *(LAS f32x4*)(LF + MF_NV + 16 * w + 4 * g) = accN;
            }
            mrun = blast + Mlast;
            WG_BAR();
            { ML_OPAQUE();
#pragma unroll
              for (int j = 0; j < 2; ++j) { const int item = tid + NWAVES * 64 * j; const int t = item >> 4, c = item & 15;
                const f32x4 h0 = *(const LAS f32x4*)(L + M2_HT + t * M2_HTS + c * 32), h1 = *(const LAS f32x4*)(L + M2_HT + t * M2_HTS + c * 32 + 16);
                float ss = (h0[0] * h0[0] + h0[1] * h0[1]) + (h0[2] * h0[2] + h0[3] * h0[3]) + (h1[0] * h1[0] + h1[1] * h1[1]) + (h1[2] * h1[2] + h1[3] * h1[3]);
                ss = grp16_sum(ss);
                const float rn = 1.0f / sqrtf(ss * (1.f / 128) + RMS_EPS);
                const v4u og = og2[j]; v4u o;
                o.x = pk2(h0[0] * rn * gn[0][0] * sigmoidf_(bflo(og[0])), h0[1] * rn * gn[0][1] * sigmoidf_(bfhi(og[0])));
                o.y = pk2(h0[2] * rn * gn[0][2] * sigmoidf_(bflo(og[1])), h0[3] * rn * gn[0][3] * sigmoidf_(bfhi(og[1])));
                o.z = pk2(h1[0] * rn * gn[1][0] * sigmoidf_(bflo(og[2])), h1[1] * rn * gn[1][1] * sigmoidf_(bfhi(og[2])));
                o.w = pk2(h1[2] * rn * gn[1][2] * sigmoidf_(bflo(og[3])), h1[3] * rn * gn[1][3] * sigmoidf_(bfhi(og[3])));
                st16_wt(CAT, (unsigned)((size_t)M * 1024 * 2), ((m0 + t) * 1024 + 512 + hh * 128 + 8 * c) * 2, o); } }
        }
        WG_BAR();
    }
#undef M2_PREFETCH
#undef ML_OPAQUE
}

constexpr int G1_RAWK = 0, G1_KWN = 35840, G1_VN = 72704, G1_W = 109568, G1_CW = 110592, G1_RAWQ = 113152, G1_RAWQS = 256;
static_assert(G1_CW + 5 * 128 * 4 <= G1_RAWQ && G1_RAWQ + 131 * G1_RAWQS <= LDSCTL_OFF && ML_NC == 4, "pass-1 LDS map");
__device__ __forceinline__ void mlstm_pass1(Frame& F, const bf16* XIN, const float* gates, bf16* QKc) {
    LAS unsigned char* L = F.lds + RING_OFF; LAS float* WL = (LAS float*)(L + G1_W); LAS float* CW = (LAS float*)(L + G1_CW);
    float* STC = (float*)(F.ws + WS_STC); float* STN = (float*)(F.ws + WS_STN); float* STS = (float*)(F.ws + WS_STS);
    const int lane0 = F.lane, w = F.wave, tid0 = F.tid;
#define G1_OPAQUE() int lane = lane0, tid = tid0; asm volatile("" : "+v"(lane), "+v"(tid)); const int fr = lane & 15, g = lane >> 4; (void)fr; (void)g; (void)tid
    for (int unit = F.vcu; unit < ML_UNITS; unit += F.G) {
        G1_OPAQUE();
        const int bh = unit / ML_G, grp = unit % ML_G; const int b = bh >> 2, hh = bh & 3; const int t0 = grp * 256; const size_t m0 = (size_t)b * SEQ + t0;
        v4u rk[5], rq[5], rv[4];
#define G1_PREFETCH(st_) do { _Pragma("unroll") for (int j = 0; j < 5; ++j) { const int ridx = tid + NWAVES * 64 * j; const int rrow = ridx >> 4, c = ridx & 15; const int tp = t0 + 128 * (st_) - 3 + rrow; \
            rk[j] = (v4u){0u, 0u, 0u, 0u}; rq[j] = (v4u){0u, 0u, 0u, 0u}; if (ridx < 131 * 16 && tp >= 0) { const bf16* row = XIN + (size_t)(b * SEQ + tp) * NIN + hh * 128 + 8 * c; rk[j] = *(const v4u*)(row + C_KM); rq[j] = *(const v4u*)(row + C_QM); } } \
        _Pragma("unroll") for (int j = 0; j < 4; ++j) { const int item = tid + NWAVES * 64 * j; rv[j] = *(const v4u*)(XIN + (m0 + 128 * (st_) + (item >> 4)) * NIN + C_VM + hh * 128 + 8 * (item & 15)); } } while (0)
        G1_PREFETCH(0);
        for (int idx = tid; idx < 640; idx += NWAVES * 64) { const int j = idx >> 7, cl = idx & 127; CW[idx] = j < 4 ? F.w_conv[j * 1024 + 512 + hh * 128 + cl] : F.b_conv[512 + hh * 128 + cl]; }
        float u4[4]; float carry = 0.f, umax = -INFINITY;
#pragma unroll
        for (int j = 0; j < 4; ++j) { const float lf = gates[(m0 + 64 * j + lane) * 8 + 4 + hh], li = gates[(m0 + 64 * j + lane) * 8 + hh];
            const float bc = wave_scan_sum(lf, lane) + carry; carry = lane_bcast(bc, 63); u4[j] = li - bc; umax = fmaxf(umax, u4[j]); }
        umax = fmaxf(umax, dppf_old<DPP_X1>(umax, umax)); umax = fmaxf(umax, dppf_old<DPP_X2>(umax, umax)); umax = fmaxf(umax, dppf_old<DPP_HMIR>(umax, umax)); umax = fmaxf(umax, dppf_old<DPP_MIR>(umax, umax));
        umax = max_x32(max_x16(umax));
        if (w == 0) {
#pragma unroll
            for (int j = 0; j < 4; ++j) WL[64 * j + lane] = __expf(u4[j] - umax); }
        const float Bg = carry, mg = carry + umax;
        f32x4 accC[8], accN;
#pragma unroll
        for (int dt = 0; dt < 8; ++dt) accC[dt] = (f32x4){0.f, 0.f, 0.f, 0.f};
        accN = (f32x4){0.f, 0.f, 0.f, 0.f};
        const bf16x8 ones = __builtin_bit_cast(bf16x8, (v4u){0x3f803f80u, 0x3f803f80u, 0x3f803f80u, 0x3f803f80u});
#pragma unroll 1
        for (int st = 0; st < 2; ++st) {
            { G1_OPAQUE();
#pragma unroll
            for (int j = 0; j < 5; ++j) { const int ridx = tid + NWAVES * 64 * j; if (ridx < 131 * 16) { *(LAS v4u*)(L + G1_RAWK + (ridx >> 4) * ML_RAWS + (ridx & 15) * 16) = rk[j]; *(LAS v4u*)(L + G1_RAWQ + (ridx >> 4) * G1_RAWQS + (ridx & 15) * 16) = rq[j]; } }
#pragma unroll
            for (int j = 0; j < 4; ++j) { const int item = tid + NWAVES * 64 * j; *(LAS v4u*)(L + G1_VN + (item >> 4) * ML_RS + (item & 15) * 16) = rv[j]; }
            if (st == 0) G1_PREFETCH(1);
            }
            WG_BAR();
            { G1_OPAQUE();
            { const int c = tid & 15;
              f32x4 qw[5][2];
#pragma unroll
              for (int j = 0; j < 4; ++j) { qw[j][0] = *(const f32x4*)(F.w_conv + j * 1024 + hh * 128 + 8 * c); qw[j][1] = *(const f32x4*)(F.w_conv + j * 1024 + hh * 128 + 8 * c + 4); }
              qw[4][0] = *(const f32x4*)(F.b_conv + hh * 128 + 8 * c); qw[4][1] = *(const f32x4*)(F.b_conv + hh * 128 + 8 * c + 4);
#pragma unroll 2
              for (int it = 0; it < 4; ++it) { const int s = (tid >> 4) + 32 * it;
                float y[8] = {qw[4][0][0], qw[4][0][1], qw[4][0][2], qw[4][0][3], qw[4][1][0], qw[4][1][1], qw[4][1][2], qw[4][1][3]};
#pragma unroll
                for (int j = 0; j < 4; ++j) { const v4u x = *(const LAS v4u*)(L + G1_RAWQ + (s + j) * G1_RAWQS + c * 16);
                    y[0] += qw[j][0][0] * bflo(x[0]); y[1] += qw[j][0][1] * bfhi(x[0]); y[2] += qw[j][0][2] * bflo(x[1]); y[3] += qw[j][0][3] * bfhi(x[1]);
                    y[4] += qw[j][1][0] * bflo(x[2]); y[5] += qw[j][1][1] * bfhi(x[2]); y[6] += qw[j][1][2] * bflo(x[3]); y[7] += qw[j][1][3] * bfhi(x[3]); }
                v4u o;
#pragma unroll
                for (int e = 0; e < 4; ++e) { float q0 = y[2 * e], q1 = y[2 * e + 1];
                    q0 = q0 * __builtin_amdgcn_rcpf(1.0f + __builtin_amdgcn_exp2f(-1.44269504089f * q0)); q1 = q1 * __builtin_amdgcn_rcpf(1.0f + __builtin_amdgcn_exp2f(-1.44269504089f * q1)); o[e] = pk2(q0, q1); }
                st16_wt(QKc, (unsigned)((size_t)M * 1024 * 2), ((m0 + 128 * st + s) * 1024 + hh * 128 + 8 * c) * 2, o); } }
            { const int c = tid & 15;
              f32x4 cw[5][2];
#pragma unroll
              for (int j = 0; j < 5; ++j) { cw[j][0] = *(const LAS f32x4*)(CW + j * 128 + 8 * c); cw[j][1] = *(const LAS f32x4*)(CW + j * 128 + 8 * c + 4); }
#pragma unroll 2
              for (int it = 0; it < 4; ++it) { const int s = (tid >> 4) + 32 * it;
                const float wsc = WL[128 * st + s];
                float y[8] = {cw[4][0][0], cw[4][0][1], cw[4][0][2], cw[4][0][3], cw[4][1][0], cw[4][1][1], cw[4][1][2], cw[4][1][3]};
#pragma unroll
                for (int j = 0; j < 4; ++j) { const v4u x = *(const LAS v4u*)(L + G1_RAWK + (s + j) * ML_RAWS + c * 16);
                    y[0] += cw[j][0][0] * bflo(x[0]); y[1] += cw[j][0][1] * bfhi(x[0]); y[2] += cw[j][0][2] * bflo(x[1]); y[3] += cw[j][0][3] * bfhi(x[1]);
                    y[4] += cw[j][1][0] * bflo(x[2]); y[5] += cw[j][1][1] * bfhi(x[2]); y[6] += cw[j][1][2] * bflo(x[3]); y[7] += cw[j][1][3] * bfhi(x[3]); }
                v4u o, ow;
#pragma unroll
                for (int e = 0; e < 4; ++e) { float k0 = y[2 * e], k1 = y[2 * e + 1];
                    k0 = k0 * __builtin_amdgcn_rcpf(1.0f + __builtin_amdgcn_exp2f(-1.44269504089f * k0)) * K_SCALE; k1 = k1 * __builtin_amdgcn_rcpf(1.0f + __builtin_amdgcn_exp2f(-1.44269504089f * k1)) * K_SCALE;
                    o[e] = pk2(k0, k1); ow[e] = pk2(k0 * wsc, k1 * wsc); }
                *(LAS v4u*)(L + G1_KWN + s * ML_RS + c * 16) = ow;
                st16_wt(QKc, (unsigned)((size_t)M * 1024 * 2), ((m0 + 128 * st + s) * 1024 + 512 + hh * 128 + 8 * c) * 2, o); } }
            }
            WG_BAR();
            { G1_OPAQUE();
            const LAS unsigned char* kp = L + G1_KWN + (8 * g + (fr >> 2)) * ML_RS + 4 * (fr & 3) * 2;
#pragma unroll
            for (int ks = 0; ks < 4; ++ks) {
                const LAS unsigned char* vp = L + G1_VN + (32 * ks + 8 * g + (fr >> 2)) * ML_RS + (16 * w + 4 * (fr & 3)) * 2;
                const v2u vlo = lds_tr16(vp), vhi = lds_tr16(vp + 4 * ML_RS); const bf16x8 vfrag = __builtin_bit_cast(bf16x8, (v4u){vlo.x, vlo.y, vhi.x, vhi.y});
#pragma unroll
                for (int dt = 0; dt < 8; ++dt) { const v2u lo = lds_tr16(kp + 32 * ks * ML_RS + 32 * dt), hi = lds_tr16(kp + (32 * ks + 4) * ML_RS + 32 * dt);
                    accC[dt] = __builtin_amdgcn_mfma_f32_16x16x32_bf16(__builtin_bit_cast(bf16x8, (v4u){lo.x, lo.y, hi.x, hi.y}), vfrag, accC[dt], 0, 0, 0); }
                const v2u lo = lds_tr16(kp + 32 * ks * ML_RS + 32 * w), hi = lds_tr16(kp + (32 * ks + 4) * ML_RS + 32 * w);
                accN = __builtin_amdgcn_mfma_f32_16x16x32_bf16(__builtin_bit_cast(bf16x8, (v4u){lo.x, lo.y, hi.x, hi.y}), ones, accN, 0, 0, 0);
            }
            }
            WG_BAR();
        }
#pragma unroll
        for (int dt = 0; dt < 8; ++dt) st16_wt(STC, (unsigned)((size_t)ML_UNITS * 16384 * 4), ((size_t)unit * 16384 + ((w * 8 + dt) * 64 + lane) * 4) * 4, __builtin_bit_cast(v4u, accC[dt]));
        if (fr == 0) *(f32x4*)(STN + unit * 128 + 16 * w + 4 * g) = accN;
        if (tid == 0) { STS[unit * 4] = mg; STS[unit * 4 + 1] = Bg; }
#undef G1_PREFETCH
    }
#undef G1_OPAQUE
}
__device__ __forceinline__ void mlstm_scan(Frame& F) {
    float* STC = (float*)(F.ws + WS_STC); float* STN = (float*)(F.ws + WS_STN); float* STS = (float*)(F.ws + WS_STS);
    const int n = 8 * (16384 + 128), stride = F.G * NWAVES * 64;
    for (int idx = (int)blockIdx.x * NWAVES * 64 + F.tid; idx < n; idx += stride) {
        const int bh = idx / (16384 + 128), el = idx % (16384 + 128);
        float m = 0.f, val = 0.f;
        float* const pb = el < 16384 ? STC + (size_t)bh * ML_G * 16384 + el : STN + bh * ML_G * 128 + (el - 16384);
        const int pstr = el < 16384 ? 16384 : 128;
        float xs[ML_G], mgs[ML_G], bgs[ML_G];
#pragma unroll
        for (int gi = 0; gi < ML_G; ++gi) { xs[gi] = pb[(size_t)gi * pstr]; mgs[gi] = STS[(bh * ML_G + gi) * 4]; bgs[gi] = STS[(bh * ML_G + gi) * 4 + 1]; }
#pragma unroll
        for (int gi = 0; gi < ML_G; ++gi) { const int unit = bh * ML_G + gi;
            pb[(size_t)gi * pstr] = val; if (el == 0) STS[unit * 4 + 2] = m;
            const float mn = fmaxf(bgs[gi] + m, mgs[gi]);
            val = __expf(bgs[gi] + m - mn) * val + __expf(mgs[gi] - mn) * xs[gi]; m = mn; }
    }
}
#ifndef P6_ALIGN
#define P6_ALIGN true
#endif
#ifndef P2_ALIGN
#define P2_ALIGN true
#endif
#ifndef GB_MODE
#define GB_MODE 0
#endif
#ifndef REP_LW
#define REP_LW 1
#endif
#ifndef REP_P7
#define REP_P7 1
#endif
#ifndef REP_FB
#define REP_FB 1
#endif
#ifndef REP_BAR_MODE
#define REP_BAR_MODE 0
#endif
#ifndef REP_BAR
#define REP_BAR 0
#endif
#ifndef REP_P0
#define REP_P0 1
#endif
#ifndef REP_P1
#define REP_P1 1
#endif
#ifndef REP_P2
#define REP_P2 1
#endif
#ifndef REP_ML1
#define REP_ML1 1
#endif
#ifndef REP_ATT
#define REP_ATT 1
#endif
#ifndef REP_CMB
#define REP_CMB 1
#endif
#ifndef REP_ML2
#define REP_ML2 1
#endif
#ifndef REP_P4
#define REP_P4 1
#endif
#ifndef REP_P5
#define REP_P5 1
#endif
#ifndef REP_P6
#define REP_P6 1
#endif
struct Args { const float* in[18]; float* out; unsigned char* ws; int ph_lo, ph_hi, li, pad; };
__global__ void __launch_bounds__(NWAVES * 64, 2) blk_fwd(Args args) {
    extern __shared__ __attribute__((aligned(16))) unsigned char lds[];
    Frame F;
    F.lds = (LAS unsigned char*)lds;
    F.MISC = (volatile LAS unsigned*)(F.lds + MISC_OFF);
    F.tid = threadIdx.x; F.lane = F.tid & 63; F.wave = __builtin_amdgcn_readfirstlane(F.tid >> 6);
    F.G = gridDim.x; { const int bx = blockIdx.x; F.vcu = (F.G % 8 == 0) ? (bx % 8) * (F.G / 8) + bx / 8 : bx; }
    unsigned char* ws = args.ws; F.ws = ws;
    F.ctl = (gu32*)(ws + WS_CTL);
    F.x = args.in[0]; F.c = args.in[1]; F.g_mix = args.in[2]; F.w_in = args.in[3]; F.w_conv = args.in[4]; F.b_conv = args.in[5]; F.b_ig = args.in[6]; F.b_fg = args.in[7];
    F.qn_g = args.in[8]; F.kn_g = args.in[9]; F.mn_g = args.in[10]; F.w_out = args.in[11]; F.g_ffn = args.in[12]; F.w_gate = args.in[13]; F.w_up = args.in[14]; F.w_down = args.in[15];
    F.w_ada = args.in[16]; F.b_ada = args.in[17]; F.out = args.out;
    for (int u = F.tid; u < (LDS_BYTES - LDSCTL_OFF) / 4; u += NWAVES * 64) ((LAS unsigned*)(F.lds + LDSCTL_OFF))[u] = 0u;
    __syncthreads();
    const int lo = args.ph_lo, hi = args.ph_hi;
    XcdBarrier bar; bar.bar = (unsigned*)(F.ctl + CW_BAR) + args.li * XCD_BAR_WORDS; bar.x = 0; bar.st = nullptr;
    if (hi - lo > 1) bar = xcd_barrier_post((unsigned*)(F.ctl + CW_BAR) + args.li * XCD_BAR_WORDS, F.MISC + 8);
#define IN(k) (lo <= (k) && (k) < hi)
#define BOTH(k) (IN(k) && IN((k) + 1))
#define GRID_BAR() xcd_barrier<GB_MODE>(bar)
    bf16* Win_t = (bf16*)(ws + WS_WIN); bf16* Wout_t = (bf16*)(ws + WS_WOUT); bf16* Wgu_t = (bf16*)(ws + WS_WGU); bf16* Wdn_t = (bf16*)(ws + WS_WDN);
    bf16* XN = (bf16*)(ws + WS_XN); bf16* XIN = (bf16*)(ws + WS_XIN); bf16* CAT = (bf16*)(ws + WS_CAT); bf16* HB = (bf16*)(ws + WS_H);
    float* mod = (float*)(ws + WS_MOD); float* gates = (float*)(ws + WS_GATES); bf16* X1B = (bf16*)(ws + WS_X1B);

    const bool split0 = (F.G == 256);
    if (IN(0)) { for (int rep = 0; rep < REP_P0; ++rep) { if (!split0) p0_prologue(F); else if (blockIdx.x < 128) p0_mod_wide(F, (int)blockIdx.x); else p0_win_copy(F, 128, 128); } if (BOTH(0)) GRID_BAR(); }
    for (int rep = 0; rep < REP_BAR; ++rep) xcd_barrier<REP_BAR_MODE>(bar);
    if (IN(1)) { if (!split0) { p0_win_copy(F, 0, F.G); __syncthreads(); } for (int rep = 0; rep < REP_P1; ++rep) { norm_rows<true>(F, F.x, F.g_mix, mod + 0 * D, mod + 1 * D, XN, gates); __syncthreads(); } if (BOTH(1)) GRID_BAR(); }
    if (IN(2)) {
        pg8::Gemm g{XN, Win_t, M, NIN, D}; pg8::StaticOrder S; S.init(M, NIN, F.G, (int)blockIdx.x);
        pg8::EpiBf16 E{XIN, NIN, (unsigned)((size_t)M * NIN * 2)};
        for (int rep = 0; rep < REP_P2; ++rep) pg8::gemm_phase<pg8::EpiBf16, pg8::StaticOrder, P2_ALIGN, true>(F.lds + RING_OFF, g, S, E);
        { const int nu = (M / 256) * (NIN / 256); const int first = (nu % F.G) ? (nu % F.G) : 0; __syncthreads(); for (int rep = 0; rep < REP_LW; ++rep) p0_late_weights(F, first); }
        if (BOTH(2)) GRID_BAR();
    }
    if (IN(3)) {
        bf16* OP = (bf16*)F.out; float* LSE = (float*)((unsigned char*)F.out + 48 * MiB);
        for (int rep = 0; rep < REP_ML1; ++rep) mlstm_pass1(F, XIN, gates, XN);
        for (int rep = 0; rep < REP_ATT; ++rep) attn_phase<false>(F, XIN, OP, LSE, CAT, 1024, AT_UNITS);
        GRID_BAR();
        mlstm_scan(F);
        for (int rep = 0; rep < REP_CMB; ++rep) attn_phase<true>(F, XIN, OP, LSE, CAT, 0, 1024);
        GRID_BAR();
        for (int rep = 0; rep < REP_ML2; ++rep) mlstm_pass2(F, XIN, XN, gates, CAT);
        if (BOTH(3)) GRID_BAR();
    }
    if (IN(4)) {
        pg8::Gemm g{CAT, Wout_t, M, D, D}; pg8::StaticOrder S; S.init(M, D, F.G, (int)blockIdx.x);
        pg8::EpiResToB16 E{F.x, X1B, D, mod + 2 * D, NMOD, SEQ, (size_t)M * D * 2};
        for (int rep = 0; rep < REP_P4; ++rep) pg8::gemm_phase<pg8::EpiResToB16, pg8::StaticOrder, true, true>(F.lds + RING_OFF, g, S, E);
        if (BOTH(4)) GRID_BAR();
    }
    if (IN(5)) { for (int rep = 0; rep < REP_P5; ++rep) norm_rows<false, true>(F, (const float*)X1B, F.g_ffn, mod + 3 * D, mod + 4 * D, XN, nullptr); if (BOTH(5)) GRID_BAR(); }
    if (IN(6)) {
        pg8::Gemm g{XN, Wgu_t, M, NGU, D}; pg8::StaticOrder S; S.init(M, NGU, F.G, (int)blockIdx.x, true);
        pg8::EpiSwiGLU E{HB, FF, (unsigned)((size_t)M * FF * 2)};
        for (int rep = 0; rep < REP_P6; ++rep) pg8::gemm_phase<pg8::EpiSwiGLU, pg8::StaticOrder, P6_ALIGN, true>(F.lds + RING_OFF, g, S, E);
        if (BOTH(6)) GRID_BAR();
    }
    if (IN(7)) {
        pg8::Gemm g{HB, Wdn_t, M, D, FF}; pg8::StaticOrder S; S.init(M, D, F.G, (int)blockIdx.x);
        pg8::EpiResFromB16 E{X1B, F.out, D, mod + 5 * D, NMOD, SEQ};
        for (int rep = 0; rep < REP_P7; ++rep) pg8::gemm_phase<pg8::EpiResFromB16, pg8::StaticOrder, true, true>(F.lds + RING_OFF, g, S, E);
    }
#undef IN
#undef BOTH
}

extern "C" void kernel_launch(void* const* d_in, const int* in_sizes, int n_in, void* d_out, int out_size, void* d_ws, size_t ws_size, hipStream_t stream) {
    static int grid = 0;
    if (grid == 0) {
        if (n_in != 18 || out_size != M * D || ws_size < WS_END) { fprintf(stderr, "kernel_launch: unexpected shapes n_in %d out %d ws %zu\n", n_in, out_size, ws_size); grid = -1; return; }
        int dev = 0, cus = 0;
        if (hipGetDevice(&dev) != hipSuccess || hipDeviceGetAttribute(&cus, hipDeviceAttributeMultiprocessorCount, dev) != hipSuccess) { grid = -1; return; }
        if (hipFuncSetAttribute((const void*)blk_fwd, hipFuncAttributeMaxDynamicSharedMemorySize, LDS_BYTES) != hipSuccess) { fprintf(stderr, "kernel_launch: hipFuncSetAttribute failed\n"); grid = -1; return; }
        int per_cu = 0;
        if (hipOccupancyMaxActiveBlocksPerMultiprocessor(&per_cu, (const void*)blk_fwd, NWAVES * 64, LDS_BYTES) != hipSuccess || per_cu < 1) { fprintf(stderr, "kernel_launch: occupancy query reports %d workgroups per CU; nothing launched\n", per_cu); (void)hipGetLastError(); grid = -1; return; }
        grid = cus;
    }
    if (grid < 0) return;
    (void)hipMemsetAsync((char*)d_ws + WS_CTL, 0, CTL_ZERO_BYTES, stream);
    Args a{};
    for (int i = 0; i < 18; ++i) a.in[i] = (const float*)d_in[i];
    a.out = (float*)d_out; a.ws = (unsigned char*)d_ws;
    int li = 0;
    auto run = [&](int lo, int hi) { a.ph_lo = lo; a.ph_hi = hi; a.li = li++; hipLaunchKernelGGL(blk_fwd, dim3(grid), dim3(NWAVES * 64), LDS_BYTES, stream, a); };
    run(0, 8);
}
```

Before: 593.9 us.

## Replace grid barriers with row-block dataflow flags and fuse residual with FFN norm

Swaps several grid-wide barriers between phases for per-row-block counters, so a workgroup waits only on the tiles it depends on. Fuses the output-projection residual epilogue with the FFN RMSNorm and adaLN through cross-tile partial sums. Also writes the attention Q/K/V columns in a head-major layout, splits the adaLN modulation GEMV across twice as many workgroups with atomic accumulation, prefetches the next rows in norm_rows, and lowers WGM from 8 to 4. This removes barrier stalls and one full pass over the activations, at the cost of spin-wait flags, timeout paths and more complex cross-workgroup ordering.

```diff
diff --git a/kernel.hip b/kernel.hip
--- a/kernel.hip
+++ b/kernel.hip
@@ -8,7 +8,7 @@
 typedef short bf16x8 __attribute__((ext_vector_type(8)));
 typedef float f32x4 __attribute__((ext_vector_type(4)));
 typedef unsigned u32x4 __attribute__((ext_vector_type(4)));
-constexpr int BM = 256, BK = 64, HALF = 128, HTB = HALF * BK * 2  , STAGE_BYTES = 8 * HTB, NXCD = 8, WGM = 8;
+constexpr int BM = 256, BK = 64, HALF = 128, HTB = HALF * BK * 2  , STAGE_BYTES = 8 * HTB, NXCD = 8, WGM = 4;
 
 __host__ __device__ __forceinline__ int lds_byte(int r, int c) { const int st = (r >> 4) * 2 + (c >> 5), rr = r & 15, cc = c & 31, ob = rr * 64 + cc * 2; return st * 1024 + (ob ^ (((ob >> 9) & 1) << 5)); }
 __host__ __device__ __forceinline__ void stage_rc(int b, int& R, int& C) { const int st = b / 1024, sb = b % 1024, swz = sb ^ (((sb >> 9) & 1) << 5); R = (st >> 1) * 16 + swz / 64; C = (st & 1) * 32 + (swz % 64) / 2; }
@@ -19,8 +19,8 @@
 
 struct StaticOrder {
     int nM, nN, nwg, G, c; bool half_tail;
-    __host__ __device__ void init(int M, int N, int G_, int c_, bool half_tail_ = false) { nM = M / BM; nN = N / BM; nwg = nM * nN; G = G_; c = c_; half_tail = half_tail_ && (nwg % G_) * 2 == G_; }
-    __host__ __device__ bool next(int i, Unit& u) const {
+    __host__ __device__ __forceinline__ void init(int M, int N, int G_, int c_, bool half_tail_ = false) { nM = M / BM; nN = N / BM; nwg = nM * nN; G = G_; c = c_; half_tail = half_tail_ && (nwg % G_) * 2 == G_; }
+    __host__ __device__ __forceinline__ bool next(int i, Unit& u) const {
         long L = (long)i * G + c; u.half = -1;
         if (half_tail && L >= (long)(nwg / G) * G) { if (i > nwg / G) return false; L = (long)(nwg / G) * G + (c >> 1); u.half = c & 1; }
         if (L >= nwg) return false;
@@ -39,6 +39,35 @@
     bf16_t* O; int ldc; unsigned obytes;
     __device__ __forceinline__ void operator()(const f32x4 (&acc)[2][2][4][2], const Unit& u, int wr, int wc, int fr, int fq) const {
         const int row0 = u.pm * BM + wr * 64 + fr; const int col0 = u.pn * BM + wc * 32 + 8 * fq;
+        const __amdgpu_buffer_rsrc_t rs = __builtin_amdgcn_make_buffer_rsrc(O, 0, obytes, 0x00020000);
+#pragma unroll
+        for (int ai = 0; ai < 2; ++ai)
+#pragma unroll
+            for (int m = 0; m < 4; ++m) { const unsigned voff = (unsigned)(((size_t)(row0 + ai * HALF + m * 16) * ldc + col0) * 2);
+#pragma unroll
+                for (int bj = 0; bj < 2; ++bj) { const f32x4 v0 = acc[ai][bj][m][0], v1 = acc[ai][bj][m][1];
+                    u32x4 w; w.x = cvt_pk_bf16(v0[0], v0[1]); w.y = cvt_pk_bf16(v0[2], v0[3]); w.z = cvt_pk_bf16(v1[0], v1[1]); w.w = cvt_pk_bf16(v1[2], v1[3]);
+                    __builtin_amdgcn_raw_buffer_store_b128(w, rs, voff + bj * HALF * 2, 0, 16); } }
+    }
+};
+struct EpiBf16HM {
+    static constexpr bool PERM = true, AFTER_DRAIN = false;
+    bf16_t* O; int ldc; unsigned obytes; bf16_t* HM; int seq;
+    __device__ __forceinline__ void operator()(const f32x4 (&acc)[2][2][4][2], const Unit& u, int wr, int wc, int fr, int fq) const {
+        const int row0 = u.pm * BM + wr * 64 + fr; const int col0 = u.pn * BM + wc * 32 + 8 * fq;
+        if (u.pn * BM < 1536) {
+            const __amdgpu_buffer_rsrc_t rs = __builtin_amdgcn_make_buffer_rsrc(HM, 0, 3 * 16 * seq * 128, 0x00020000);
+            const int b = (u.pm * BM) / seq; const int s0 = row0 - b * seq;
+#pragma unroll
+            for (int bj = 0; bj < 2; ++bj) { const int col = col0 + bj * HALF; const unsigned pbase = (unsigned)(((((col >> 9) * 2 + b) * 8 + ((col >> 6) & 7)) * seq + s0) * 64 + (col & 63)) * 2u;
+#pragma unroll
+                for (int ai = 0; ai < 2; ++ai)
+#pragma unroll
+                    for (int m = 0; m < 4; ++m) { const f32x4 v0 = acc[ai][bj][m][0], v1 = acc[ai][bj][m][1];
+                        u32x4 w; w.x = cvt_pk_bf16(v0[0], v0[1]); w.y = cvt_pk_bf16(v0[2], v0[3]); w.z = cvt_pk_bf16(v1[0], v1[1]); w.w = cvt_pk_bf16(v1[2], v1[3]);
+                        __builtin_amdgcn_raw_buffer_store_b128(w, rs, pbase + (unsigned)((ai * HALF + m * 16) * 128), 0, 16); } }
+            return;
+        }
         const __amdgpu_buffer_rsrc_t rs = __builtin_amdgcn_make_buffer_rsrc(O, 0, obytes, 0x00020000);
 #pragma unroll
         for (int ai = 0; ai < 2; ++ai)
@@ -195,8 +224,8 @@
 constexpr int C_QA = 0, C_KA = 512, C_VA = 1024, C_QM = 1536, C_KM = 2048, C_VM = 2560, C_OG = 3072;
 constexpr float RMS_EPS = 1e-6f;
 constexpr size_t MiB = 1u << 20;
-constexpr size_t WS_CTL = 0, CTL_ZERO_BYTES = 32 * 1024;
-constexpr size_t WS_MOD = 1 * MiB;
+constexpr size_t WS_CTL = 0, CTL_ZERO_BYTES = 128 * 1024;
+constexpr size_t WS_MOD = 64 * 1024;
 constexpr size_t WS_GATES = 1 * MiB + 512 * 1024;
 constexpr size_t WS_WIN = 2 * MiB, WS_WOUT = 9 * MiB, WS_WGU = 11 * MiB, WS_WDN = 22 * MiB;
 constexpr size_t WS_STC = 28 * MiB, WS_STN = 44 * MiB, WS_STS = 44 * MiB + 512 * 1024;
@@ -205,10 +234,12 @@
 constexpr size_t WS_XIN = 112 * MiB;
 constexpr size_t WS_H = 112 * MiB;
 constexpr size_t WS_X1B = 200 * MiB;
+constexpr int NXM = 2048;
+constexpr size_t WS_HM = 176 * MiB;
 constexpr size_t WS_AUX = 232 * MiB;
 constexpr size_t WS_END = 256 * MiB;
 static_assert(WS_WDN + (size_t)D * FF * 2 <= WS_STC && WS_XIN + (size_t)M * NIN * 2 <= 224 * MiB && WS_H + (size_t)M * FF * 2 <= WS_X1B && WS_X1B + (size_t)M * D * 2 <= WS_AUX, "ws map");
-constexpr int CW_TMO = 0, CW_CODE = 1, CW_READY = 32, CW_MODCNT = 64, CW_BAR = 4096;
+constexpr int CW_TMO = 0, CW_CODE = 1, CW_READY = 32, CW_MODCNT = 64, CW_BAR = 4096, CW_RB = 7680  , CW_RB2 = 7936  , CW_RB3 = 1024  , CW_RB1 = 1280  , CW_RB4 = 1536  , CW_RBM = 2048  ;
 constexpr unsigned CW_MAGIC = 0x600DF00Du;
 constexpr int RING_OFF = 0, RING_BYTES = 131072;
 constexpr int LDSCTL_OFF = 147456, MISC_OFF = LDSCTL_OFF + 320;
@@ -234,6 +265,14 @@
     const __amdgpu_buffer_rsrc_t rs = __builtin_amdgcn_make_buffer_rsrc(base, 0, (int)nbytes, 0x00020000);
     __builtin_amdgcn_raw_buffer_store_b128(v, rs, (unsigned)byte_off, 0, 16);
 }
+__device__ __forceinline__ void st8_wt(void* base, unsigned nbytes, size_t byte_off, v2u v) {
+    const __amdgpu_buffer_rsrc_t rs = __builtin_amdgcn_make_buffer_rsrc(base, 0, (int)nbytes, 0x00020000);
+    __builtin_amdgcn_raw_buffer_store_b64(v, rs, (unsigned)byte_off, 0, 16);
+}
+__device__ __forceinline__ void st4_wt(void* base, unsigned nbytes, size_t byte_off, float v) {
+    const __amdgpu_buffer_rsrc_t rs = __builtin_amdgcn_make_buffer_rsrc(base, 0, (int)nbytes, 0x00020000);
+    __builtin_amdgcn_raw_buffer_store_b32(__builtin_bit_cast(unsigned, v), rs, (unsigned)byte_off, 0, 16);
+}
 __device__ __forceinline__ float bf2f(unsigned short u) { return __builtin_bit_cast(float, (unsigned)u << 16); }
 __device__ __forceinline__ float bflo(unsigned w) { return __builtin_bit_cast(float, w << 16); }
 __device__ __forceinline__ float bfhi(unsigned w) { return __builtin_bit_cast(float, w & 0xffff0000u); }
@@ -263,7 +302,7 @@
     return fmaxf(v, row == 0 ? ninf : row == 1 ? s0 : row == 2 ? fmaxf(s0, s1) : fmaxf(fmaxf(s0, s1), s2));
 }
 __device__ __forceinline__ float silu(float x) { return x / (1.0f + __expf(-x)); }
-__device__ __forceinline__ float sigmoidf_(float x) { return 1.0f / (1.0f + __expf(-x)); }
+__device__ __forceinline__ float sigmoidf_(float x) { return __builtin_amdgcn_rcpf(1.0f + __builtin_amdgcn_exp2f(-1.44269504089f * x)); }
 __device__ __forceinline__ float log_sigmoid(float z) { return fminf(z, 0.f) - log1pf(__expf(-fabsf(z))); }
 
 #define XB_TMO      128
@@ -400,20 +439,21 @@
     LAS float* red = (LAS float*)(F.lds + RING_OFF);
     LAS float* scl = (LAS float*)(F.lds + RING_OFF + 32768);
     float* mod = (float*)(F.ws + WS_MOD);
+    const int jc = j & 127, kh = j >> 7, kbeg = kh * (D / 2), kend = kbeg + D / 2;
     for (int i = F.tid; i < 2 * D; i += NWAVES * 64) scl[i] = silu(F.c[i]);
     __syncthreads();
     const int t = F.tid, q = t % 12, r = t / 12;
     if (t < 504) {
         f32x4 a0 = (f32x4){0.f, 0.f, 0.f, 0.f}, a1 = a0;
-        const float* wp = F.w_ada + 48 * j + 4 * q;
-#pragma unroll 5
-        for (int k = r; k < D; k += 42) { const f32x4 w = __builtin_nontemporal_load((const f32x4*)(wp + (size_t)k * NMOD)); a0 += w * scl[k]; a1 += w * scl[D + k]; }
+        const float* wp = F.w_ada + 48 * jc + 4 * q;
+#pragma unroll 4
+        for (int k = kbeg + r; k < kend; k += 42) { const f32x4 w = __builtin_nontemporal_load((const f32x4*)(wp + (size_t)k * NMOD)); a0 += w * scl[k]; a1 += w * scl[D + k]; }
         *(LAS f32x4*)(red + (r * 12 + q) * 8) = a0; *(LAS f32x4*)(red + (r * 12 + q) * 8 + 4) = a1;
     }
     __syncthreads();
-    if (t < 96) { const int b = t / 48, col = t % 48, qq = col >> 2, e = col & 3; float s = 0.f;
+    if (t < 96) { const int b = t / 48, col = t % 48, qq = col >> 2, e = col & 3; float s = kh == 0 ? F.b_ada[48 * jc + col] : 0.f;
         for (int rr = 0; rr < 42; ++rr) s += red[(rr * 12 + qq) * 8 + b * 4 + e];
-        mod[b * NMOD + 48 * j + col] = s + F.b_ada[48 * j + col]; }
+        (void)__hip_atomic_fetch_add(mod + b * NMOD + 48 * jc + col, s, __ATOMIC_RELAXED, __HIP_MEMORY_SCOPE_AGENT); }
     __syncthreads();
 }
 __device__ __forceinline__ void p0_win_copy(Frame& F, int wg0, int nwg) {
@@ -440,33 +480,40 @@
     }
 }
 template <bool GATES, bool SRCB16 = false>
-__device__ __forceinline__ void norm_rows(Frame& F, const float* src, const float* g, const float* mshift, const float* mscale, bf16* XN, float* gates) {
+__device__ __forceinline__ void norm_rows(Frame& F, const float* src, const float* g, const float* mshift, const float* mscale, bf16* XN, float* gates, bool affine = false, unsigned* modcnt = nullptr, unsigned* tmo = nullptr) {
     LAS float* gwl = (LAS float*)(F.lds + RING_OFF);
+    const int gw = affine ? (M / F.G) * F.vcu + F.wave : F.vcu * NWAVES + F.wave, NGW = affine ? NWAVES : F.G * NWAVES, rend = affine ? (M / F.G) * (F.vcu + 1) : M;
+    f32x4 v[4], v2[4], nv[4], nv2[4];
+#define NR_LOAD(dst, dst2, m_) do { const int ma_ = (m_), mb_ = (m_) + NGW < rend ? (m_) + NGW : (m_); \
+        if (SRCB16) { const GAS v2u* xr = (const GAS v2u*)((const bf16*)src + (size_t)ma_ * D) + 2 * F.lane; const GAS v2u* xr2 = (const GAS v2u*)((const bf16*)src + (size_t)mb_ * D) + 2 * F.lane; \
+            _Pragma("unroll") for (int j = 0; j < 4; ++j) { const v2u a = xr[128 * (j >> 1) + (j & 1)], b2 = xr2[128 * (j >> 1) + (j & 1)]; dst[j] = (f32x4){bflo(a.x), bfhi(a.x), bflo(a.y), bfhi(a.y)}; dst2[j] = (f32x4){bflo(b2.x), bfhi(b2.x), bflo(b2.y), bfhi(b2.y)}; } } \
+        else { const GAS f32x4* xr = (const GAS f32x4*)(src + (size_t)ma_ * D) + 2 * F.lane; const GAS f32x4* xr2 = (const GAS f32x4*)(src + (size_t)mb_ * D) + 2 * F.lane; \
+            _Pragma("unroll") for (int j = 0; j < 4; ++j) { dst[j] = __builtin_nontemporal_load(xr + 128 * (j >> 1) + (j & 1)); dst2[j] = __builtin_nontemporal_load(xr2 + 128 * (j >> 1) + (j & 1)); } } } while (0)
+    if (gw < rend) NR_LOAD(v, v2, gw);
+    LAS float* gsl = gwl + 8 * D;
     if (GATES) {
         for (int i = F.tid; i < 8 * D; i += NWAVES * 64) { const int k = i >> 3, j = i & 7; gwl[j * D + k] = F.w_in[(size_t)k * INC + NIN + j]; }
+        if (modcnt) {
+            if (F.tid == 0) { unsigned sp = 0u;
+                while (__hip_atomic_load(modcnt, __ATOMIC_RELAXED, __HIP_MEMORY_SCOPE_AGENT) < 86u) { __builtin_amdgcn_s_sleep(32);
+                    if ((++sp & 63u) == 0u) { if (__hip_atomic_load(tmo, __ATOMIC_RELAXED, __HIP_MEMORY_SCOPE_AGENT)) break; if (sp > (1u << 16)) { atomicAdd(tmo, 1u); break; } } }
+                __builtin_amdgcn_fence(__ATOMIC_ACQUIRE, "agent"); }
+            __syncthreads();
+        }
+        for (int i = F.tid; i < 2 * D; i += NWAVES * 64) { const int b = i >> 10, k = i & (D - 1); gsl[b * 2 * D + k] = g[k] * (mscale[(size_t)b * NMOD + k] + 1.0f); gsl[b * 2 * D + D + k] = mshift[(size_t)b * NMOD + k]; }
         __syncthreads();
     }
-    const int gw = F.vcu * NWAVES + F.wave, NGW = F.G * NWAVES;
     f32x4 gs[4], sh[4]; int bcur = -1;
-    for (int m = gw; m < M; m += 2 * NGW) {
-        const int m2 = m + NGW; const bool has2 = m2 < M;
-        f32x4 v[4], v2[4];
-        if (SRCB16) {
-            const GAS v2u* xr = (const GAS v2u*)((const bf16*)src + (size_t)m * D) + F.lane; const GAS v2u* xr2 = (const GAS v2u*)((const bf16*)src + (size_t)(has2 ? m2 : m) * D) + F.lane;
-#pragma unroll
-            for (int j = 0; j < 4; ++j) { const v2u a = xr[64 * j], b2 = xr2[64 * j]; v[j] = (f32x4){bflo(a.x), bfhi(a.x), bflo(a.y), bfhi(a.y)}; v2[j] = (f32x4){bflo(b2.x), bfhi(b2.x), bflo(b2.y), bfhi(b2.y)}; }
-        } else {
-            const GAS f32x4* xr = (const GAS f32x4*)(src + (size_t)m * D) + F.lane; const GAS f32x4* xr2 = (const GAS f32x4*)(src + (size_t)(has2 ? m2 : m) * D) + F.lane;
-#pragma unroll
-            for (int j = 0; j < 4; ++j) { v[j] = __builtin_nontemporal_load(xr + 64 * j); v2[j] = __builtin_nontemporal_load(xr2 + 64 * j); }
-        }
+    for (int m = gw; m < rend; m += 2 * NGW) {
+        const int m2 = m + NGW; const bool has2 = m2 < rend;
+        if (m + 2 * NGW < rend) NR_LOAD(nv, nv2, m + 2 * NGW);
 #pragma unroll 1
         for (int half = 0; half < 2; ++half) {
             if (half == 1 && !has2) break;
             const int mm = half ? m2 : m; const int b = mm / SEQ;
-            if (b != bcur) { bcur = b;
-#pragma unroll
-                for (int j = 0; j < 4; ++j) { const int k0 = 256 * j + 4 * F.lane; gs[j] = *(const f32x4*)(g + k0) * (*(const f32x4*)(mscale + (size_t)b * NMOD + k0) + 1.0f); sh[j] = *(const f32x4*)(mshift + (size_t)b * NMOD + k0); } }
+            if (!GATES && b != bcur) { bcur = b;
+#pragma unroll
+                for (int j = 0; j < 4; ++j) { const int k0 = 512 * (j >> 1) + 8 * F.lane + 4 * (j & 1); gs[j] = *(const f32x4*)(g + k0) * (*(const f32x4*)(mscale + (size_t)b * NMOD + k0) + 1.0f); sh[j] = *(const f32x4*)(mshift + (size_t)b * NMOD + k0); } }
             float ss = 0.f;
 #pragma unroll
             for (int j = 0; j < 4; ++j) { if (half) v[j] = v2[j]; ss += (v[j].x * v[j].x + v[j].y * v[j].y) + (v[j].z * v[j].z + v[j].w * v[j].w); }
@@ -474,12 +521,14 @@
             float ga[8];
 #pragma unroll
             for (int c = 0; c < 8; ++c) ga[c] = 0.f;
-            GAS unsigned long long* o8 = (GAS unsigned long long*)(XN + (size_t)mm * D) + F.lane;
+            v2u hp = (v2u){0u, 0u};
 #pragma unroll
             for (int j = 0; j < 4; ++j) {
-                const int k0 = 256 * j + 4 * F.lane;
+                const int k0 = 512 * (j >> 1) + 8 * F.lane + 4 * (j & 1);
+                if (GATES) { gs[j] = *(const LAS f32x4*)(gsl + b * 2 * D + k0); sh[j] = *(const LAS f32x4*)(gsl + b * 2 * D + D + k0); }
                 const f32x4 h = (v[j] * rstd) * gs[j] + sh[j];
-                o8[64 * j] = (unsigned long long)pk2(h.x, h.y) | ((unsigned long long)pk2(h.z, h.w) << 32);
+                if (j & 1) st16_wt(XN, (unsigned)((size_t)M * D * 2), ((size_t)mm * D + k0 - 4) * 2, (v4u){hp.x, hp.y, pk2(h.x, h.y), pk2(h.z, h.w)});
+                hp = (v2u){pk2(h.x, h.y), pk2(h.z, h.w)};
                 if (GATES) {
 #pragma unroll
                     for (int c = 0; c < 8; ++c) { const f32x4 w4 = *(const LAS f32x4*)(gwl + c * D + k0); ga[c] += (h.x * w4.x + h.y * w4.y) + (h.z * w4.z + h.w * w4.w); }
@@ -498,7 +547,10 @@
                     gates[(size_t)mm * 8 + c] = c < 4 ? gv + F.b_ig[c] : log_sigmoid(gv + F.b_fg[c - 4]); }
             }
         }
-    }
+#pragma unroll
+        for (int j = 0; j < 4; ++j) { v[j] = nv[j]; v2[j] = nv2[j]; }
+    }
+#undef NR_LOAD
 }
 namespace pg8 {
 struct EpiResToB16 {
@@ -522,6 +574,81 @@
                     st16_wt(out, (unsigned)out_bytes, (off + bj * HALF) * 2, __builtin_bit_cast(v4u, w)); } }
     }
 };
+struct EpiResNorm {
+    static constexpr bool PERM = true, AFTER_DRAIN = true;
+    const float* base; bf16_t* out; bf16_t* xn; int ldc; const float* gate; const float* gffn; const float* shf; const float* scf; int gate_stride; int rows_per_batch; size_t out_bytes;
+    float* part; unsigned* cnt; unsigned* tmo; int Mrows; int nN; float eps;
+    __device__ __forceinline__ void fused(f32x4 (&acc)[2][2][4][2], const Unit& u, int wr, int wc, int fr, int fq, PG8_LAS unsigned char* lds, int wid, int lane) const {
+        const int tid = wid * 64 + lane;
+        const int col0 = u.pn * BM + wc * 32 + 8 * fq; const int b = (u.pm * BM) / rows_per_batch;
+        PG8_LAS float* rs = (PG8_LAS float*)lds;
+        {
+            f32x4 gv[2][2];
+#pragma unroll
+            for (int bj = 0; bj < 2; ++bj)
+#pragma unroll
+                for (int n = 0; n < 2; ++n) gv[bj][n] = *(const f32x4*)(gate + (size_t)b * gate_stride + col0 + bj * HALF + n * 4);
+#pragma unroll
+            for (int ai = 0; ai < 2; ++ai)
+#pragma unroll
+                for (int m = 0; m < 4; ++m) { const size_t off = (size_t)(u.pm * BM + ai * HALF + wr * 64 + m * 16 + fr) * ldc + col0;
+                    float s = 0.f;
+#pragma unroll
+                    for (int bj = 0; bj < 2; ++bj) { const f32x4 b0 = __builtin_nontemporal_load((const f32x4*)(base + off + bj * HALF)), b1 = __builtin_nontemporal_load((const f32x4*)(base + off + bj * HALF + 4));
+                        const f32x4 o0 = b0 + gv[bj][0] * acc[ai][bj][m][0], o1 = b1 + gv[bj][1] * acc[ai][bj][m][1];
+                        acc[ai][bj][m][0] = o0; acc[ai][bj][m][1] = o1;
+                        s += (o0[0] * o0[0] + o0[1] * o0[1]) + (o0[2] * o0[2] + o0[3] * o0[3]) + (o1[0] * o1[0] + o1[1] * o1[1]) + (o1[2] * o1[2] + o1[3] * o1[3]);
+                    }
+                    s = sum_x32(sum_x16(s));
+                    if (fq == (m & 3)) rs[wc * 256 + ai * HALF + wr * 64 + m * 16 + fr] = s; }
+        }
+        __syncthreads();
+        if (tid < 256) { const float s = (rs[tid] + rs[256 + tid]) + (rs[512 + tid] + rs[768 + tid]);
+            __hip_atomic_store(part + (size_t)u.pn * Mrows + u.pm * BM + tid, s, __ATOMIC_RELAXED, __HIP_MEMORY_SCOPE_AGENT); }
+        asm volatile("s_waitcnt vmcnt(0)" ::: "memory");
+        __syncthreads();
+        if (tid == 0) {
+            unsigned* c = cnt + 4 * u.pm;
+            __hip_atomic_fetch_add(c, 1u, __ATOMIC_RELAXED, __HIP_MEMORY_SCOPE_AGENT);
+        }
+#pragma unroll
+        for (int ai = 0; ai < 2; ++ai)
+#pragma unroll
+            for (int m = 0; m < 4; ++m) { const size_t off = (size_t)(u.pm * BM + ai * HALF + wr * 64 + m * 16 + fr) * ldc + col0;
+#pragma unroll
+                for (int bj = 0; bj < 2; ++bj) { const f32x4 o0 = acc[ai][bj][m][0], o1 = acc[ai][bj][m][1];
+                    u32x4 w; w.x = cvt_pk_bf16(o0[0], o0[1]); w.y = cvt_pk_bf16(o0[2], o0[3]); w.z = cvt_pk_bf16(o1[0], o1[1]); w.w = cvt_pk_bf16(o1[2], o1[3]);
+                    st16_wt(out, (unsigned)out_bytes, (off + bj * HALF) * 2, __builtin_bit_cast(v4u, w)); } }
+        if (tid == 0) {
+            unsigned* c = cnt + 4 * u.pm;
+            unsigned sp = 0u;
+            while (__hip_atomic_load(c, __ATOMIC_RELAXED, __HIP_MEMORY_SCOPE_AGENT) < (unsigned)nN) { __builtin_amdgcn_s_sleep(1);
+                if ((++sp & 255u) == 0u) { if (__hip_atomic_load(tmo, __ATOMIC_RELAXED, __HIP_MEMORY_SCOPE_AGENT)) break; if (sp > (1u << 18)) { atomicAdd(tmo, 1u); break; } } }
+        }
+        __syncthreads();
+        if (tid < 256) { float s = 0.f;
+            for (int j = 0; j < nN; ++j) s += __hip_atomic_load(part + (size_t)j * Mrows + u.pm * BM + tid, __ATOMIC_RELAXED, __HIP_MEMORY_SCOPE_AGENT);
+            rs[1024 + tid] = 1.0f / sqrtf(s * (1.0f / (float)ldc) + eps); }
+        __syncthreads();
+        {
+            f32x4 gs[2][2], sh[2][2];
+#pragma unroll
+            for (int bj = 0; bj < 2; ++bj)
+#pragma unroll
+                for (int n = 0; n < 2; ++n) { const int c = col0 + bj * HALF + n * 4;
+                    gs[bj][n] = *(const f32x4*)(gffn + c) * (*(const f32x4*)(scf + (size_t)b * gate_stride + c) + 1.0f); sh[bj][n] = *(const f32x4*)(shf + (size_t)b * gate_stride + c); }
+#pragma unroll
+            for (int ai = 0; ai < 2; ++ai)
+#pragma unroll
+                for (int m = 0; m < 4; ++m) { const size_t off = (size_t)(u.pm * BM + ai * HALF + wr * 64 + m * 16 + fr) * ldc + col0;
+                    const float rstd = rs[1024 + ai * HALF + wr * 64 + m * 16 + fr];
+#pragma unroll
+                    for (int bj = 0; bj < 2; ++bj) { const f32x4 h0 = (acc[ai][bj][m][0] * rstd) * gs[bj][0] + sh[bj][0], h1 = (acc[ai][bj][m][1] * rstd) * gs[bj][1] + sh[bj][1];
+                        u32x4 w; w.x = cvt_pk_bf16(h0[0], h0[1]); w.y = cvt_pk_bf16(h0[2], h0[3]); w.z = cvt_pk_bf16(h1[0], h1[1]); w.w = cvt_pk_bf16(h1[2], h1[3]);
+                        st16_wt(xn, (unsigned)out_bytes, (off + bj * HALF) * 2, __builtin_bit_cast(v4u, w)); } }
+        }
+    }
+};
 struct EpiResFromB16 {
     static constexpr bool PERM = true, AFTER_DRAIN = false;
     const bf16_t* base; float* out; int ldc; const float* gate; int gate_stride; int rows_per_batch;
@@ -543,7 +670,7 @@
     }
 };
 }
-constexpr int AT_KROWS = 256, AT_KSTR = 144  , AT_VSTR = 144  ;
+constexpr int AT_KROWS = 256, AT_KSTR = 128  , AT_VSTR = 144  ;
 constexpr int AT_VT_OFF = AT_KROWS * AT_KSTR, AT_BUF = AT_VT_OFF + AT_KROWS * AT_VSTR;
 constexpr int AT_RK_OFF = LDSCTL_OFF + 1024;
 static_assert(2 * AT_BUF <= LDSCTL_OFF && AT_RK_OFF + 2 * AT_KROWS * 4 <= LDS_BYTES, "attention LDS double buffer");
@@ -554,12 +681,12 @@
 __device__ __forceinline__ void at_prefetch(const Frame& F, const bf16* XIN, int u, v4u (&pk)[4], v4u (&pv)[4], v4u (&pq)[2]) {
     const AtUnit U = at_decode(u); const int w = F.wave, fr = F.lane & 15, g = F.lane >> 4;
     const int kr0 = F.tid >> 3, c = F.tid & 7;
-    const bf16* row0 = XIN + ((long)U.b * SEQ + (long)(U.i0 - 128 + kr0) * U.r + U.rho) * NIN + U.h * 64 + 8 * c;
-    const long step = (long)64 * U.r * NIN;
+    const bf16* row0 = XIN + ((long)(U.b * 8 + U.h) * SEQ + (long)(U.i0 - 128 + kr0) * U.r + U.rho) * 64 + 8 * c;
+    const long step = (long)64 * U.r * 64; constexpr long C_KA = (long)16 * SEQ * 64, C_VA = (long)32 * SEQ * 64;
 #pragma unroll
     for (int it = 0; it < 4; ++it) { pk[it] = (v4u){0u, 0u, 0u, 0u}; pv[it] = (v4u){0u, 0u, 0u, 0u};
         if (U.i0 - 128 + kr0 + 64 * it >= 0) { pk[it] = *(const v4u*)(row0 + it * step + C_KA); pv[it] = *(const v4u*)(row0 + it * step + C_VA); } }
-    const bf16* qrow = XIN + ((size_t)U.b * SEQ + (size_t)(U.i0 + 16 * w + fr) * U.r + U.rho) * NIN + C_QA + U.h * 64 + 8 * g;
+    const bf16* qrow = XIN + ((size_t)(U.b * 8 + U.h) * SEQ + (size_t)(U.i0 + 16 * w + fr) * U.r + U.rho) * 64 + 8 * g;
     pq[0] = *(const v4u*)qrow; pq[1] = *(const v4u*)(qrow + 32);
 }
 struct AtCarry { bf16x8 qf[2]; };
@@ -575,7 +702,7 @@
 #pragma unroll
         for (int e = 0; e < 4; ++e) { const unsigned ke = kv[e]; const bf16n2 k2 = __builtin_bit_cast(bf16n2, ke);     ss = __builtin_amdgcn_fdot2_f32_bf16(k2, k2, ss, false); }
         ss = grp8_sum(ss);
-        *(LAS v4u*)(KL + kr * AT_KSTR + c * 16) = kv;
+        *(LAS v4u*)(KL + kr * AT_KSTR + ((c ^ (kr & 7)) * 16)) = kv;
         *(LAS v4u*)(VL + kr * AT_VSTR + c * 16) = pv[it];
         if (c == 0) RK[kr] = __builtin_amdgcn_rsqf(ss * (1.f / 64) + RMS_EPS); }
     {
@@ -611,7 +738,7 @@
 #pragma unroll
     for (int kt = 0; kt < 9; ++kt) { sacc[kt] = (f32x4){0.f, 0.f, 0.f, 0.f};
 #pragma unroll
-        for (int ks = 0; ks < 2; ++ks) { const bf16x8 a = *(const LAS bf16x8*)(KL + (16 * w + 16 * kt + fr) * AT_KSTR + (32 * ks + 8 * g) * 2);
+        for (int ks = 0; ks < 2; ++ks) { const bf16x8 a = *(const LAS bf16x8*)(KL + (16 * w + 16 * kt + fr) * AT_KSTR + (((4 * ks + g) ^ (fr & 7)) * 16));
             sacc[kt] = __builtin_amdgcn_mfma_f32_16x16x32_bf16(a, C.qf[ks], sacc[kt], 0, 0, 0); }
         sacc[kt] = sacc[kt] * *(const LAS f32x4*)(RK + 16 * w + 16 * kt + 4 * g); }
 #pragma unroll
@@ -675,18 +802,17 @@
         for (int i = 0; i < 8; ++i) { const int d = 32 * ks + 8 * g + i; gqk[8 * ks + i] = F.qn_g[d] * F.kn_g[d]; }
     const int per = (uend - ubeg + F.G - 1) / F.G; const int u0 = ubeg + F.vcu * per; const int u1 = (u0 + per < uend) ? u0 + per : uend; const int n = u1 - u0;
     if (n <= 0) return;
-    v4u pkA[4], pvA[4], pqA[2], pkB[4], pvB[4], pqB[2]; AtCarry cur, nxt;
+    v4u pkA[4], pvA[4], pqA[2]; AtCarry cur, nxt;
     at_prefetch(F, XIN, u0, pkA, pvA, pqA);
-    if (n > 1) at_prefetch(F, XIN, u0 + 1, pkB, pvB, pqB);
     at_stage<CMB>(F, OP, LSE, u0, 0, pkA, pvA, pqA, gqk, cur);
-    if (n > 2) at_prefetch(F, XIN, u0 + 2, pkA, pvA, pqA);
+    if (n > 1) at_prefetch(F, XIN, u0 + 1, pkA, pvA, pqA);
     WG_BAR();
     for (int i = 0; i < n; i += 2) {
-        if (i + 1 < n) { at_stage<CMB>(F, OP, LSE, u0 + i + 1, 1, pkB, pvB, pqB, gqk, nxt); if (i + 3 < n) at_prefetch(F, XIN, u0 + i + 3, pkB, pvB, pqB); }
+        if (i + 1 < n) { at_stage<CMB>(F, OP, LSE, u0 + i + 1, 1, pkA, pvA, pqA, gqk, nxt); if (i + 2 < n) at_prefetch(F, XIN, u0 + i + 2, pkA, pvA, pqA); }
         at_compute<CMB>(F, OP, LSE, CAT, u0 + i, 0, cur);
         WG_BAR();
         if (i + 1 < n) {
-            if (i + 2 < n) { at_stage<CMB>(F, OP, LSE, u0 + i + 2, 0, pkA, pvA, pqA, gqk, cur); if (i + 4 < n) at_prefetch(F, XIN, u0 + i + 4, pkA, pvA, pqA); }
+            if (i + 2 < n) { at_stage<CMB>(F, OP, LSE, u0 + i + 2, 0, pkA, pvA, pqA, gqk, cur); if (i + 3 < n) at_prefetch(F, XIN, u0 + i + 3, pkA, pvA, pqA); }
             at_compute<CMB>(F, OP, LSE, CAT, u0 + i + 1, 1, nxt);
             WG_BAR();
         }
@@ -724,7 +850,7 @@
         ML_OPAQUE(); \
         _Pragma("unroll") for (int j = 0; j < 2; ++j) { const int item = tid + NWAVES * 64 * j; const size_t mr = (size_t)b_ * SEQ + t0_ + (item >> 4); const int c = item & 15; \
             rq[j] = *(const v4u*)(QKc + mr * 1024 + hh_ * 128 + 8 * c); rk[j] = *(const v4u*)(QKc + mr * 1024 + 512 + hh_ * 128 + 8 * c); \
-            rv[j] = *(const v4u*)(XIN + mr * NIN + C_VM + hh_ * 128 + 8 * c); ro[j] = *(const v4u*)(XIN + mr * NIN + C_OG + hh_ * 128 + 8 * c); } \
+            rv[j] = *(const v4u*)(XIN + mr * NXM + C_VM + hh_ * 128 + 8 * c); ro[j] = *(const v4u*)(XIN + mr * NXM + C_OG + hh_ * 128 + 8 * c); } \
         glf = gates[((size_t)b_ * SEQ + t0_ + lane) * 8 + 4 + hh_]; gli = gates[((size_t)b_ * SEQ + t0_ + lane) * 8 + hh_]; } while (0)
     if (F.vcu < ML_UNITS) M2_PREFETCH(F.vcu, 0);
     for (int unit = F.vcu; unit < ML_UNITS; unit += F.G) {
@@ -843,7 +969,7 @@
                 const f32x4 h0 = *(const LAS f32x4*)(L + M2_HT + t * M2_HTS + c * 32), h1 = *(const LAS f32x4*)(L + M2_HT + t * M2_HTS + c * 32 + 16);
                 float ss = (h0[0] * h0[0] + h0[1] * h0[1]) + (h0[2] * h0[2] + h0[3] * h0[3]) + (h1[0] * h1[0] + h1[1] * h1[1]) + (h1[2] * h1[2] + h1[3] * h1[3]);
                 ss = grp16_sum(ss);
-                const float rn = 1.0f / sqrtf(ss * (1.f / 128) + RMS_EPS);
+                const float rn = __builtin_amdgcn_rsqf(ss * (1.f / 128) + RMS_EPS);
                 const v4u og = og2[j]; v4u o;
                 o.x = pk2(h0[0] * rn * gn[0][0] * sigmoidf_(bflo(og[0])), h0[1] * rn * gn[0][1] * sigmoidf_(bfhi(og[0])));
                 o.y = pk2(h0[2] * rn * gn[0][2] * sigmoidf_(bflo(og[1])), h0[3] * rn * gn[0][3] * sigmoidf_(bfhi(og[1])));
@@ -860,7 +986,7 @@
 constexpr int G1_RAWK = 0, G1_KWN = 35840, G1_VN = 72704, G1_W = 109568, G1_CW = 110592, G1_RAWQ = 113152, G1_RAWQS = 256;
 static_assert(G1_CW + 5 * 128 * 4 <= G1_RAWQ && G1_RAWQ + 131 * G1_RAWQS <= LDSCTL_OFF && ML_NC == 4, "pass-1 LDS map");
 __device__ __forceinline__ void mlstm_pass1(Frame& F, const bf16* XIN, const float* gates, bf16* QKc) {
-    LAS unsigned char* L = F.lds + RING_OFF; LAS float* WL = (LAS float*)(L + G1_W); LAS float* CW = (LAS float*)(L + G1_CW);
+    LAS unsigned char* L = F.lds + RING_OFF; LAS float* WL = (LAS float*)(L + G1_W); LAS float* CW = (LAS float*)(L + G1_CW); LAS float* CWQ = (LAS float*)(F.lds + LDSCTL_OFF + 1024);
     float* STC = (float*)(F.ws + WS_STC); float* STN = (float*)(F.ws + WS_STN); float* STS = (float*)(F.ws + WS_STS);
     const int lane0 = F.lane, w = F.wave, tid0 = F.tid;
 #define G1_OPAQUE() int lane = lane0, tid = tid0; asm volatile("" : "+v"(lane), "+v"(tid)); const int fr = lane & 15, g = lane >> 4; (void)fr; (void)g; (void)tid
@@ -869,10 +995,11 @@
         const int bh = unit / ML_G, grp = unit % ML_G; const int b = bh >> 2, hh = bh & 3; const int t0 = grp * 256; const size_t m0 = (size_t)b * SEQ + t0;
         v4u rk[5], rq[5], rv[4];
 #define G1_PREFETCH(st_) do { _Pragma("unroll") for (int j = 0; j < 5; ++j) { const int ridx = tid + NWAVES * 64 * j; const int rrow = ridx >> 4, c = ridx & 15; const int tp = t0 + 128 * (st_) - 3 + rrow; \
-            rk[j] = (v4u){0u, 0u, 0u, 0u}; rq[j] = (v4u){0u, 0u, 0u, 0u}; if (ridx < 131 * 16 && tp >= 0) { const bf16* row = XIN + (size_t)(b * SEQ + tp) * NIN + hh * 128 + 8 * c; rk[j] = *(const v4u*)(row + C_KM); rq[j] = *(const v4u*)(row + C_QM); } } \
-        _Pragma("unroll") for (int j = 0; j < 4; ++j) { const int item = tid + NWAVES * 64 * j; rv[j] = *(const v4u*)(XIN + (m0 + 128 * (st_) + (item >> 4)) * NIN + C_VM + hh * 128 + 8 * (item & 15)); } } while (0)
+            rk[j] = (v4u){0u, 0u, 0u, 0u}; rq[j] = (v4u){0u, 0u, 0u, 0u}; if (ridx < 131 * 16 && tp >= 0) { const bf16* row = XIN + (size_t)(b * SEQ + tp) * NXM + hh * 128 + 8 * c; rk[j] = *(const v4u*)(row + C_KM); rq[j] = *(const v4u*)(row + C_QM); } } \
+        _Pragma("unroll") for (int j = 0; j < 4; ++j) { const int item = tid + NWAVES * 64 * j; rv[j] = *(const v4u*)(XIN + (m0 + 128 * (st_) + (item >> 4)) * NXM + C_VM + hh * 128 + 8 * (item & 15)); } } while (0)
         G1_PREFETCH(0);
-        for (int idx = tid; idx < 640; idx += NWAVES * 64) { const int j = idx >> 7, cl = idx & 127; CW[idx] = j < 4 ? F.w_conv[j * 1024 + 512 + hh * 128 + cl] : F.b_conv[512 + hh * 128 + cl]; }
+        for (int idx = tid; idx < 640; idx += NWAVES * 64) { const int j = idx >> 7, cl = idx & 127; CW[idx] = j < 4 ? F.w_conv[j * 1024 + 512 + hh * 128 + cl] : F.b_conv[512 + hh * 128 + cl];
+            CWQ[idx] = j < 4 ? F.w_conv[j * 1024 + hh * 128 + cl] : F.b_conv[hh * 128 + cl]; }
         float u4[4]; float carry = 0.f, umax = -INFINITY;
 #pragma unroll
         for (int j = 0; j < 4; ++j) { const float lf = gates[(m0 + 64 * j + lane) * 8 + 4 + hh], li = gates[(m0 + 64 * j + lane) * 8 + hh];
@@ -902,8 +1029,7 @@
             { const int c = tid & 15;
               f32x4 qw[5][2];
 #pragma unroll
-              for (int j = 0; j < 4; ++j) { qw[j][0] = *(const f32x4*)(F.w_conv + j * 1024 + hh * 128 + 8 * c); qw[j][1] = *(const f32x4*)(F.w_conv + j * 1024 + hh * 128 + 8 * c + 4); }
-              qw[4][0] = *(const f32x4*)(F.b_conv + hh * 128 + 8 * c); qw[4][1] = *(const f32x4*)(F.b_conv + hh * 128 + 8 * c + 4);
+              for (int j = 0; j < 5; ++j) { qw[j][0] = *(const LAS f32x4*)(CWQ + j * 128 + 8 * c); qw[j][1] = *(const LAS f32x4*)(CWQ + j * 128 + 8 * c + 4); }
 #pragma unroll 2
               for (int it = 0; it < 4; ++it) { const int s = (tid >> 4) + 32 * it;
                 float y[8] = {qw[4][0][0], qw[4][0][1], qw[4][0][2], qw[4][0][3], qw[4][1][0], qw[4][1][1], qw[4][1][2], qw[4][1][3]};
@@ -962,20 +1088,20 @@
 }
 __device__ __forceinline__ void mlstm_scan(Frame& F) {
     float* STC = (float*)(F.ws + WS_STC); float* STN = (float*)(F.ws + WS_STN); float* STS = (float*)(F.ws + WS_STS);
-    const int n = 8 * (16384 + 128), stride = F.G * NWAVES * 64;
+    const int n = 8 * 16384, stride = F.G * NWAVES * 64;
     for (int idx = (int)blockIdx.x * NWAVES * 64 + F.tid; idx < n; idx += stride) {
-        const int bh = idx / (16384 + 128), el = idx % (16384 + 128);
-        float m = 0.f, val = 0.f;
-        float* const pb = el < 16384 ? STC + (size_t)bh * ML_G * 16384 + el : STN + bh * ML_G * 128 + (el - 16384);
-        const int pstr = el < 16384 ? 16384 : 128;
-        float xs[ML_G], mgs[ML_G], bgs[ML_G];
-#pragma unroll
-        for (int gi = 0; gi < ML_G; ++gi) { xs[gi] = pb[(size_t)gi * pstr]; mgs[gi] = STS[(bh * ML_G + gi) * 4]; bgs[gi] = STS[(bh * ML_G + gi) * 4 + 1]; }
+        const int bh = idx >> 14, el = idx & 16383; const bool hasn = el < 128;
+        float m = 0.f, val = 0.f, valn = 0.f;
+        float* const pb = STC + (size_t)bh * ML_G * 16384 + el; float* const pn = STN + bh * ML_G * 128 + (hasn ? el : 0);
+        float xs[ML_G], xn[ML_G], mgs[ML_G], bgs[ML_G];
+#pragma unroll
+        for (int gi = 0; gi < ML_G; ++gi) { xs[gi] = pb[(size_t)gi * 16384]; xn[gi] = hasn ? pn[gi * 128] : 0.f; mgs[gi] = STS[(bh * ML_G + gi) * 4]; bgs[gi] = STS[(bh * ML_G + gi) * 4 + 1]; }
 #pragma unroll
         for (int gi = 0; gi < ML_G; ++gi) { const int unit = bh * ML_G + gi;
-            pb[(size_t)gi * pstr] = val; if (el == 0) STS[unit * 4 + 2] = m;
+            pb[(size_t)gi * 16384] = val; if (hasn) pn[gi * 128] = valn; if (el == 0) STS[unit * 4 + 2] = m;
             const float mn = fmaxf(bgs[gi] + m, mgs[gi]);
-            val = __expf(bgs[gi] + m - mn) * val + __expf(mgs[gi] - mn) * xs[gi]; m = mn; }
+            const float ca = __expf(bgs[gi] + m - mn), cb = __expf(mgs[gi] - mn);
+            val = ca * val + cb * xs[gi]; valn = ca * valn + cb * xn[gi]; m = mn; }
     }
 }
 #ifndef P6_ALIGN
@@ -1052,48 +1178,136 @@
     if (hi - lo > 1) bar = xcd_barrier_post((unsigned*)(F.ctl + CW_BAR) + args.li * XCD_BAR_WORDS, F.MISC + 8);
 #define IN(k) (lo <= (k) && (k) < hi)
 #define BOTH(k) (IN(k) && IN((k) + 1))
-#define GRID_BAR() xcd_barrier<GB_MODE>(bar)
+#ifndef BAR_REP
+#define BAR_REP 0
+#endif
+#define GRID_BAR() do { _Pragma("unroll 1") for (int r_ = 0; r_ <= BAR_REP; ++r_) xcd_barrier<GB_MODE>(bar); } while (0)
     bf16* Win_t = (bf16*)(ws + WS_WIN); bf16* Wout_t = (bf16*)(ws + WS_WOUT); bf16* Wgu_t = (bf16*)(ws + WS_WGU); bf16* Wdn_t = (bf16*)(ws + WS_WDN);
     bf16* XN = (bf16*)(ws + WS_XN); bf16* XIN = (bf16*)(ws + WS_XIN); bf16* CAT = (bf16*)(ws + WS_CAT); bf16* HB = (bf16*)(ws + WS_H);
-    float* mod = (float*)(ws + WS_MOD); float* gates = (float*)(ws + WS_GATES); bf16* X1B = (bf16*)(ws + WS_X1B);
-
+    float* mod = (float*)(ws + WS_MOD); float* gates = (float*)(ws + WS_GATES); bf16* X1B = (bf16*)(ws + WS_X1B); bf16* HM = (bf16*)(ws + WS_HM); bf16* XIM = XIN - 1536;
+
+    const bool fuse5 = (M / pg8::BM) * (D / pg8::BM) <= F.G && IN(4) && IN(5);
+    const bool chain34 = fuse5 && IN(3);
+    const bool chain46 = chain34 && IN(6);
+    const bool chain67 = IN(6) && IN(7) && (M / pg8::BM) * (D / pg8::BM) <= F.G;
     const bool split0 = (F.G == 256);
-    if (IN(0)) { for (int rep = 0; rep < REP_P0; ++rep) { if (!split0) p0_prologue(F); else if (blockIdx.x < 128) p0_mod_wide(F, (int)blockIdx.x); else p0_win_copy(F, 128, 128); } if (BOTH(0)) GRID_BAR(); }
-    for (int rep = 0; rep < REP_BAR; ++rep) xcd_barrier<REP_BAR_MODE>(bar);
-    if (IN(1)) { if (!split0) { p0_win_copy(F, 0, F.G); __syncthreads(); } for (int rep = 0; rep < REP_P1; ++rep) { norm_rows<true>(F, F.x, F.g_mix, mod + 0 * D, mod + 1 * D, XN, gates); __syncthreads(); } if (BOTH(1)) GRID_BAR(); }
+    const bool chain12 = split0 && IN(1) && IN(2);
+    const bool chain01 = chain12 && IN(0);
+    if (IN(0)) {
+        if (!chain01) { for (int rep = 0; rep < REP_P0; ++rep) { if (!split0) p0_prologue(F); else { p0_mod_wide(F, (int)blockIdx.x); p0_win_copy(F, 0, 256); } } if (BOTH(0)) GRID_BAR(); }
+        else {
+            p0_mod_wide(F, (int)blockIdx.x);
+            asm volatile("s_waitcnt vmcnt(0)" ::: "memory");
+            __syncthreads();
+            if (F.tid == 0 && (blockIdx.x & 127) < 43) __hip_atomic_fetch_add((unsigned*)(F.ctl + CW_RBM), 1u, __ATOMIC_RELAXED, __HIP_MEMORY_SCOPE_AGENT);
+            p0_win_copy(F, 0, 256);
+            asm volatile("s_waitcnt vmcnt(0)" ::: "memory");
+            __syncthreads();
+            if (F.tid == 0) __hip_atomic_fetch_add((unsigned*)(F.ctl + CW_RBM) + 4, 1u, __ATOMIC_RELAXED, __HIP_MEMORY_SCOPE_AGENT);
+        }
+    }
+    if (IN(1)) { if (!split0) { p0_win_copy(F, 0, F.G); __syncthreads(); } for (int rep = 0; rep < REP_P1; ++rep) { norm_rows<true>(F, F.x, F.g_mix, mod + 0 * D, mod + 1 * D, XN, gates, chain12, chain01 ? (unsigned*)(F.ctl + CW_RBM) : nullptr, (unsigned*)(F.ctl + CW_TMO)); __syncthreads(); }
+        if (chain12) {
+            asm volatile("s_waitcnt vmcnt(0)" ::: "memory");
+            __syncthreads();
+            if (F.tid == 0) __hip_atomic_fetch_add((unsigned*)(F.ctl + CW_RB1) + 4 * (F.vcu >> 2), 1u, __ATOMIC_RELAXED, __HIP_MEMORY_SCOPE_AGENT);
+        } else if (BOTH(1)) GRID_BAR(); }
     if (IN(2)) {
         pg8::Gemm g{XN, Win_t, M, NIN, D}; pg8::StaticOrder S; S.init(M, NIN, F.G, (int)blockIdx.x);
-        pg8::EpiBf16 E{XIN, NIN, (unsigned)((size_t)M * NIN * 2)};
-        for (int rep = 0; rep < REP_P2; ++rep) pg8::gemm_phase<pg8::EpiBf16, pg8::StaticOrder, P2_ALIGN, true>(F.lds + RING_OFF, g, S, E);
+        if (chain12) {
+            if (F.tid < 64) {
+                const int l = F.lane; pg8::Unit ul; ul.pm = 0; bool have = false; if (l < 8) have = S.next(l, ul);
+                unsigned* c1 = (unsigned*)(F.ctl + CW_RB1) + 4 * ul.pm; unsigned* tmo = (unsigned*)(F.ctl + CW_TMO); unsigned sp = 0u; unsigned need = 4u;
+                if (chain01 && l == 8) { have = true; c1 = (unsigned*)(F.ctl + CW_RBM) + 4; need = 256u; }
+                for (;;) {
+                    const bool ok = !have || __hip_atomic_load(c1, __ATOMIC_RELAXED, __HIP_MEMORY_SCOPE_AGENT) >= need;
+                    if (__all(ok)) break;
+                    __builtin_amdgcn_s_sleep(1);
+                    if ((++sp & 255u) == 0u) { if (__builtin_amdgcn_readfirstlane((int)__hip_atomic_load(tmo, __ATOMIC_RELAXED, __HIP_MEMORY_SCOPE_AGENT)) != 0) break; if (sp > (1u << 18)) { if (l == 0) atomicAdd(tmo, 1u); break; } } }
+                __builtin_amdgcn_fence(__ATOMIC_ACQUIRE, "agent");
+            }
+            __syncthreads();
+        }
+        pg8::EpiBf16HM E{XIM, NXM, (unsigned)((size_t)M * NXM * 2 + 3072), HM, SEQ};
+        for (int rep = 0; rep < REP_P2; ++rep) pg8::gemm_phase<pg8::EpiBf16HM, pg8::StaticOrder, P2_ALIGN, true>(F.lds + RING_OFF, g, S, E);
         { const int nu = (M / 256) * (NIN / 256); const int first = (nu % F.G) ? (nu % F.G) : 0; __syncthreads(); for (int rep = 0; rep < REP_LW; ++rep) p0_late_weights(F, first); }
         if (BOTH(2)) GRID_BAR();
     }
     if (IN(3)) {
         bf16* OP = (bf16*)F.out; float* LSE = (float*)((unsigned char*)F.out + 48 * MiB);
-        for (int rep = 0; rep < REP_ML1; ++rep) mlstm_pass1(F, XIN, gates, XN);
-        for (int rep = 0; rep < REP_ATT; ++rep) attn_phase<false>(F, XIN, OP, LSE, CAT, 1024, AT_UNITS);
+        for (int rep = 0; rep < REP_ML1; ++rep) mlstm_pass1(F, XIM, gates, XN);
+        for (int rep = 0; rep < REP_ATT; ++rep) attn_phase<false>(F, HM, OP, LSE, CAT, 1024, AT_UNITS);
         GRID_BAR();
         mlstm_scan(F);
-        for (int rep = 0; rep < REP_CMB; ++rep) attn_phase<true>(F, XIN, OP, LSE, CAT, 0, 1024);
+        for (int rep = 0; rep < REP_CMB; ++rep) attn_phase<true>(F, HM, OP, LSE, CAT, 0, 1024);
         GRID_BAR();
-        for (int rep = 0; rep < REP_ML2; ++rep) mlstm_pass2(F, XIN, XN, gates, CAT);
-        if (BOTH(3)) GRID_BAR();
+        for (int rep = 0; rep < REP_ML2; ++rep) mlstm_pass2(F, XIM, XN, gates, CAT);
+        if (chain34) {
+            asm volatile("s_waitcnt vmcnt(0)" ::: "memory");
+            __syncthreads();
+            if (F.tid == 0) for (int unit = F.vcu; unit < ML_UNITS; unit += F.G) { const int bh = unit / ML_G, grp = unit % ML_G;
+                __hip_atomic_fetch_add((unsigned*)(F.ctl + CW_RB2) + 4 * ((bh >> 2) * (SEQ / 256) + grp), 1u, __ATOMIC_RELAXED, __HIP_MEMORY_SCOPE_AGENT); }
+        } else if (BOTH(3)) GRID_BAR();
     }
     if (IN(4)) {
         pg8::Gemm g{CAT, Wout_t, M, D, D}; pg8::StaticOrder S; S.init(M, D, F.G, (int)blockIdx.x);
-        pg8::EpiResToB16 E{F.x, X1B, D, mod + 2 * D, NMOD, SEQ, (size_t)M * D * 2};
-        for (int rep = 0; rep < REP_P4; ++rep) pg8::gemm_phase<pg8::EpiResToB16, pg8::StaticOrder, true, true>(F.lds + RING_OFF, g, S, E);
-        if (BOTH(4)) GRID_BAR();
-    }
-    if (IN(5)) { for (int rep = 0; rep < REP_P5; ++rep) norm_rows<false, true>(F, (const float*)X1B, F.g_ffn, mod + 3 * D, mod + 4 * D, XN, nullptr); if (BOTH(5)) GRID_BAR(); }
+        pg8::Unit u0; u0.pm = 0; (void)S.next(0, u0);
+        if (chain34) {
+            if (F.tid == 0) { unsigned* c = (unsigned*)(F.ctl + CW_RB2) + 4 * u0.pm; unsigned* tmo = (unsigned*)(F.ctl + CW_TMO); unsigned sp = 0u;
+                while (__hip_atomic_load(c, __ATOMIC_RELAXED, __HIP_MEMORY_SCOPE_AGENT) < 4u) { __builtin_amdgcn_s_sleep(1);
+                    if ((++sp & 255u) == 0u) { if (__hip_atomic_load(tmo, __ATOMIC_RELAXED, __HIP_MEMORY_SCOPE_AGENT)) break; if (sp > (1u << 18)) { atomicAdd(tmo, 1u); break; } } }
+                __builtin_amdgcn_fence(__ATOMIC_ACQUIRE, "agent"); }
+            __syncthreads();
+        }
+        if (fuse5) {
+            pg8::EpiResNorm E{F.x, X1B, XN, D, mod + 2 * D, F.g_ffn, mod + 3 * D, mod + 4 * D, NMOD, SEQ, (size_t)M * D * 2, (float*)(ws + WS_AUX), (unsigned*)(F.ctl + CW_RB), (unsigned*)(F.ctl + CW_TMO), M, D / pg8::BM, RMS_EPS};
+            pg8::gemm_phase<pg8::EpiResNorm, pg8::StaticOrder, true, true>(F.lds + RING_OFF, g, S, E);
+        } else {
+            pg8::EpiResToB16 E{F.x, X1B, D, mod + 2 * D, NMOD, SEQ, (size_t)M * D * 2};
+            for (int rep = 0; rep < REP_P4; ++rep) pg8::gemm_phase<pg8::EpiResToB16, pg8::StaticOrder, true, true>(F.lds + RING_OFF, g, S, E);
+        }
+        if (chain46) {
+            asm volatile("s_waitcnt vmcnt(0)" ::: "memory");
+            __syncthreads();
+            if (F.tid == 0) __hip_atomic_fetch_add((unsigned*)(F.ctl + CW_RB3) + 4 * u0.pm, 1u, __ATOMIC_RELAXED, __HIP_MEMORY_SCOPE_AGENT);
+        } else if (BOTH(4)) GRID_BAR();
+    }
+    if (IN(5) && !fuse5) { for (int rep = 0; rep < REP_P5; ++rep) norm_rows<false, true>(F, (const float*)X1B, F.g_ffn, mod + 3 * D, mod + 4 * D, XN, nullptr); if (BOTH(5)) GRID_BAR(); }
     if (IN(6)) {
         pg8::Gemm g{XN, Wgu_t, M, NGU, D}; pg8::StaticOrder S; S.init(M, NGU, F.G, (int)blockIdx.x, true);
+        if (chain46) {
+            if (F.tid < 64) {
+                const int l = F.lane; pg8::Unit ul; ul.pm = 0; bool have = false; if (l < 8) have = S.next(l, ul);
+                unsigned* c2 = (unsigned*)(F.ctl + CW_RB2) + 4 * l; unsigned* c3 = (unsigned*)(F.ctl + CW_RB3) + 4 * ul.pm; unsigned* tmo = (unsigned*)(F.ctl + CW_TMO); unsigned sp = 0u;
+                bool ok2 = false, ok3 = !have;
+                for (;;) {
+                    if (!ok2) ok2 = __hip_atomic_load(c2, __ATOMIC_RELAXED, __HIP_MEMORY_SCOPE_AGENT) >= 4u;
+                    if (!ok3) ok3 = __hip_atomic_load(c3, __ATOMIC_RELAXED, __HIP_MEMORY_SCOPE_AGENT) >= 4u;
+                    if (__all(ok2 && ok3)) break;
+                    __builtin_amdgcn_s_sleep(2);
+                    if ((++sp & 255u) == 0u) { if (__builtin_amdgcn_readfirstlane((int)__hip_atomic_load(tmo, __ATOMIC_RELAXED, __HIP_MEMORY_SCOPE_AGENT)) != 0) break; if (sp > (1u << 18)) { if (l == 0) atomicAdd(tmo, 1u); break; } } }
+                __builtin_amdgcn_fence(__ATOMIC_ACQUIRE, "agent");
+            }
+            __syncthreads();
+        }
         pg8::EpiSwiGLU E{HB, FF, (unsigned)((size_t)M * FF * 2)};
         for (int rep = 0; rep < REP_P6; ++rep) pg8::gemm_phase<pg8::EpiSwiGLU, pg8::StaticOrder, P6_ALIGN, true>(F.lds + RING_OFF, g, S, E);
-        if (BOTH(6)) GRID_BAR();
+        if (chain67) {
+            asm volatile("s_waitcnt vmcnt(0)" ::: "memory");
+            __syncthreads();
+            if (F.tid < 8) { pg8::Unit ul; ul.pm = 0; ul.half = -1; if (S.next(F.tid, ul)) __hip_atomic_fetch_add((unsigned*)(F.ctl + CW_RB4) + 4 * ul.pm, ul.half < 0 ? 2u : 1u, __ATOMIC_RELAXED, __HIP_MEMORY_SCOPE_AGENT); }
+        } else if (BOTH(6)) GRID_BAR();
     }
     if (IN(7)) {
         pg8::Gemm g{HB, Wdn_t, M, D, FF}; pg8::StaticOrder S; S.init(M, D, F.G, (int)blockIdx.x);
+        if (chain67) {
+            pg8::Unit u7; u7.pm = 0; (void)S.next(0, u7);
+            if (F.tid == 0) { unsigned* c = (unsigned*)(F.ctl + CW_RB4) + 4 * u7.pm; unsigned* tmo = (unsigned*)(F.ctl + CW_TMO); unsigned sp = 0u;
+                while (__hip_atomic_load(c, __ATOMIC_RELAXED, __HIP_MEMORY_SCOPE_AGENT) < 2u * (NGU / 256)) { __builtin_amdgcn_s_sleep(1);
+                    if ((++sp & 255u) == 0u) { if (__hip_atomic_load(tmo, __ATOMIC_RELAXED, __HIP_MEMORY_SCOPE_AGENT)) break; if (sp > (1u << 18)) { atomicAdd(tmo, 1u); break; } } }
+                __builtin_amdgcn_fence(__ATOMIC_ACQUIRE, "agent"); }
+            __syncthreads();
+        }
         pg8::EpiResFromB16 E{X1B, F.out, D, mod + 5 * D, NMOD, SEQ};
         for (int rep = 0; rep < REP_P7; ++rep) pg8::gemm_phase<pg8::EpiResFromB16, pg8::StaticOrder, true, true>(F.lds + RING_OFF, g, S, E);
     }
```

After: 571.4 us. -3.8%, faster.
